# Optimization experiments

Hardware: AMD Instinct MI355X
Metric: run time of the kernel (lower is better)

## Reference

```python
"""Hybrid decoder layer (Hymba-style parallel head groups) with two causal token mixers.

Per layer: RMSNorm -> ONE combined input projection whose columns are partitioned into
  [q | k | v | z_attn]  for the MoBA block-sparse attention group (16 heads x 128)
  [h | B | C | z_conv]  for the short gated convolution group (16 channel groups x 128)
The attention group uses T5 relative-position bias (table shared across layers).
Each group output is multiplied by a SiLU gate of its own width (Mamba-block style widening),
the two group outputs are concatenated and mapped by ONE output projection, then added to the
residual stream. A final RMSNorm follows the stack.

Inputs:
  x           (BATCH, SEQ, D_MODEL)
  norm_gain   (DEPTH, D_MODEL)
  w_in        (DEPTH, D_MODEL, 4*ATTN_W + 4*CONV_W)
  conv_w      (DEPTH, CONV_WIDTH, CONV_W)
  w_out       (DEPTH, ATTN_W + CONV_W, D_MODEL)
  rel_bias    (NUM_BUCKETS, N_ATTN_HEADS)   shared by all layers
  final_gain  (D_MODEL,)
Output: (BATCH, SEQ, D_MODEL)
"""
import math
import jax
import jax.numpy as jnp
from jax import lax

D_MODEL = 4096
BATCH = 1
SEQ = 8192
DEPTH = 1

MIX_W = D_MODEL
HEAD_DIM = 128
ATTN_W = MIX_W // 2
CONV_W = MIX_W - ATTN_W
N_ATTN_HEADS = ATTN_W // HEAD_DIM
BLOCK = 256
TOPK = 3
QCHUNK = 32
CONV_WIDTH = 3
NUM_BUCKETS = 32
MAX_DISTANCE = 128
EPS = 1e-6
PROJ_W = 4 * ATTN_W + 4 * CONV_W


def rmsnorm(x, g):
    xf = x.astype(jnp.float32)
    y = xf * lax.rsqrt(jnp.mean(xf * xf, axis=-1, keepdims=True) + EPS)
    return (y * g.astype(jnp.float32)).astype(x.dtype)


def rel_bucket(dist):
    """T5 unidirectional bucket of distance q_pos - k_pos (negative -> bucket 0, masked anyway)."""
    n = jnp.maximum(dist, 0)
    max_exact = NUM_BUCKETS // 2
    nf = jnp.maximum(n, 1).astype(jnp.float32)
    large = max_exact + (jnp.log(nf / max_exact) / math.log(MAX_DISTANCE / max_exact)
                         * (NUM_BUCKETS - max_exact)).astype(jnp.int32)
    large = jnp.minimum(large, NUM_BUCKETS - 1)
    return jnp.where(n < max_exact, n, large)


def moba_attention(q, k, v, rel_bias):
    """q, k, v: (B, S, H, Dh). Causal MoBA: top-k fully-past blocks by q.mean(k) + own block."""
    B, S, H, Dh = q.shape
    nb = -(-S // BLOCK)
    s_pad = nb * BLOCK
    pad = ((0, 0), (0, s_pad - S), (0, 0), (0, 0))
    kp = jnp.pad(k, pad)
    vp = jnp.pad(v, pad)
    kb = kp.reshape(B, nb, BLOCK, H, Dh)
    vb = vp.reshape(B, nb, BLOCK, H, Dh)
    kmean = jnp.mean(kb.astype(jnp.float32), axis=2)

    pos = jnp.arange(S)
    qblk = pos // BLOCK
    gate = jnp.einsum('bshd,bnhd->bhsn', q.astype(jnp.float32), kmean)
    past = jnp.arange(nb)[None, :] < qblk[:, None]
    gate = jnp.where(past[None, None], gate, -jnp.inf)
    k_eff = min(TOPK, nb)
    _, sel = lax.top_k(gate, k_eff)
    valid = jnp.arange(k_eff)[None, :] < qblk[:, None]

    kbh = kb.transpose(0, 3, 1, 2, 4)
    vbh = vb.transpose(0, 3, 1, 2, 4)
    bias_tab = rel_bias.T.astype(jnp.float32)
    b_i = jnp.arange(B)[:, None, None, None]
    h_i = jnp.arange(H)[None, :, None, None]
    kin = jnp.arange(BLOCK)
    scale = Dh ** -0.5

    def chunk(c):
        start = c * QCHUNK
        qpos = start + jnp.arange(QCHUNK)
        q_c = lax.dynamic_slice_in_dim(q, start, QCHUNK, 1)
        sel_c = lax.dynamic_slice_in_dim(sel, start, QCHUNK, 2)
        val_c = lax.dynamic_slice_in_dim(valid, start, QCHUNK, 0)
        k_sel = kbh[b_i, h_i, sel_c]
        v_sel = vbh[b_i, h_i, sel_c]
        kpos = sel_c[..., None] * BLOCK + kin
        dist = qpos[None, None, :, None, None] - kpos
        bias_s = bias_tab[h_i[..., None], rel_bucket(dist)]
        l_sel = jnp.einsum('bqhd,bhqnkd->bhqnk', q_c, k_sel).astype(jnp.float32) * scale + bias_s
        l_sel = jnp.where(val_c[None, None, :, :, None], l_sel, -jnp.inf)
        own = start // BLOCK
        k_own = lax.dynamic_slice_in_dim(kp, own * BLOCK, BLOCK, 1)
        v_own = lax.dynamic_slice_in_dim(vp, own * BLOCK, BLOCK, 1)
        dist_o = qpos[:, None] - (own * BLOCK + kin)[None, :]
        bias_o = bias_tab[:, rel_bucket(dist_o)]
        l_own = jnp.einsum('bqhd,bkhd->bhqk', q_c, k_own).astype(jnp.float32) * scale + bias_o[None]
        l_own = jnp.where((dist_o >= 0)[None, None], l_own, -jnp.inf)
        logits = jnp.concatenate([l_sel.reshape(B, H, QCHUNK, k_eff * BLOCK), l_own], axis=-1)
        p = jax.nn.softmax(logits, axis=-1).astype(v.dtype)
        p_sel = p[..., :k_eff * BLOCK].reshape(B, H, QCHUNK, k_eff, BLOCK)
        p_own = p[..., k_eff * BLOCK:]
        return (jnp.einsum('bhqnk,bhqnkd->bqhd', p_sel, v_sel)
                + jnp.einsum('bhqk,bkhd->bqhd', p_own, v_own))

    out = lax.map(chunk, jnp.arange(S // QCHUNK))
    return jnp.moveaxis(out, 0, 1).reshape(B, S, H, Dh)


def short_conv(u, w):
    """Causal depthwise conv over positions. u: (B, S, C), w: (CONV_WIDTH, C)."""
    S = u.shape[1]
    up = jnp.pad(u, ((0, 0), (CONV_WIDTH - 1, 0), (0, 0)))
    y = up[:, 0:S] * w[0]
    for j in range(1, CONV_WIDTH):
        y = y + up[:, j:j + S] * w[j]
    return y


def setup_inputs(seed: int = 0) -> dict:
    key = jax.random.key(seed)
    ks = jax.random.split(key, 8)
    x = jax.random.normal(ks[0], (BATCH, SEQ, D_MODEL), jnp.float32)
    norm_gain = 1.0 + 0.02 * jax.random.normal(ks[1], (DEPTH, D_MODEL), jnp.float32)
    w_in = jax.random.normal(ks[2], (DEPTH, D_MODEL, PROJ_W), jnp.float32) * D_MODEL ** -0.5
    conv_w = jax.random.normal(ks[3], (DEPTH, CONV_WIDTH, CONV_W), jnp.float32) * CONV_WIDTH ** -0.5
    w_out = jax.random.normal(ks[4], (DEPTH, ATTN_W + CONV_W, D_MODEL), jnp.float32) * (ATTN_W + CONV_W) ** -0.5
    rel_bias = 0.5 * jax.random.normal(ks[5], (NUM_BUCKETS, N_ATTN_HEADS), jnp.float32)
    final_gain = 1.0 + 0.02 * jax.random.normal(ks[6], (D_MODEL,), jnp.float32)
    return {"x": x, "norm_gain": norm_gain, "w_in": w_in, "conv_w": conv_w,
            "w_out": w_out, "rel_bias": rel_bias, "final_gain": final_gain}


def reference(x, norm_gain, w_in, conv_w, w_out, rel_bias, final_gain):
    B, S, _ = x.shape
    split_at = [ATTN_W, 2 * ATTN_W, 3 * ATTN_W, 4 * ATTN_W,
                4 * ATTN_W + CONV_W, 4 * ATTN_W + 2 * CONV_W, 4 * ATTN_W + 3 * CONV_W]
    h = x
    for l in range(DEPTH):
        u = rmsnorm(h, norm_gain[l])
        proj = jnp.einsum('bsd,df->bsf', u, w_in[l])
        q, k, v, z_a, hc, b_gate, c_gate, z_c = jnp.split(proj, split_at, axis=-1)
        q = q.reshape(B, S, N_ATTN_HEADS, HEAD_DIM)
        k = k.reshape(B, S, N_ATTN_HEADS, HEAD_DIM)
        v = v.reshape(B, S, N_ATTN_HEADS, HEAD_DIM)
        attn = moba_attention(q, k, v, rel_bias).reshape(B, S, ATTN_W) * jax.nn.silu(z_a)
        conv = b_gate * short_conv(c_gate * hc, conv_w[l]) * jax.nn.silu(z_c)
        mixed = jnp.concatenate([attn, conv], axis=-1)
        h = h + jnp.einsum('bsf,fd->bsd', mixed, w_out[l])
    return rmsnorm(h, final_gain)
```

## Files before the change

### kernel.hip

```cpp
#include <hip/hip_runtime.h>
#include <cstdio>
#include <cstdint>
#include <cmath>

#ifndef MK_DOUBLE
#define MK_DOUBLE -1
#endif
#ifndef MK_N_LAUNCHES
#define MK_N_LAUNCHES 1
#endif

#define LAS __attribute__((address_space(3)))
#define GAS __attribute__((address_space(1)))
typedef unsigned short bf16_t;
typedef short bf16x8 __attribute__((ext_vector_type(8)));
typedef short s16x4 __attribute__((ext_vector_type(4)));
typedef float f32x4 __attribute__((ext_vector_type(4)));
typedef float f32x16 __attribute__((ext_vector_type(16)));
typedef unsigned u32x4 __attribute__((ext_vector_type(4)));
typedef unsigned u32x2 __attribute__((ext_vector_type(2)));
typedef float f32x2_t __attribute__((ext_vector_type(2)));
typedef __bf16 bf16x2_t __attribute__((ext_vector_type(2)));

constexpr int HSQ = 8192 + 16;
constexpr int SEQ = 8192, DM = 4096, PW = 16384, AW = 2048, NH = 16, HD = 128, BLK = 256, NB = 32;
constexpr int COL_Q = 0, COL_K = 2048, COL_V = 4096, COL_ZA = 6144, COL_HC = 8192, COL_BG = 10240, COL_CG = 12288, COL_ZC = 14336;
constexpr float EPS = 1e-6f;
constexpr float LOG2E = 1.4426950408889634f;
constexpr float QK_C = 0.08838834764831845f * LOG2E / 8.f;

__device__ __forceinline__ unsigned cvtpk(float lo, float hi) { f32x2_t v = {lo, hi}; bf16x2_t b = __builtin_convertvector(v, bf16x2_t); return __builtin_bit_cast(unsigned, b); }
__device__ __forceinline__ float bf_lo(unsigned w) { return __uint_as_float(w << 16); }
__device__ __forceinline__ float bf_hi(unsigned w) { return __uint_as_float(w & 0xffff0000u); }
__device__ __forceinline__ float silu_f(float z) { return z * __builtin_amdgcn_rcpf(1.f + __builtin_amdgcn_exp2f(-LOG2E * z)); }
__device__ __forceinline__ int hw_lane() { int l; asm volatile("v_mbcnt_lo_u32_b32 %0, -1, 0\n\tv_mbcnt_hi_u32_b32 %0, -1, %0" : "=v"(l)); return l; }
__device__ __forceinline__ int crow(int r, int hi) { return (r & 3) + 8 * (r >> 2) + 4 * hi; }

namespace pg8 {
#define PG8_LAS __attribute__((address_space(3)))
__device__ __forceinline__ void glds16s(const void* sbase, unsigned voff, unsigned lds_dst) {
    unsigned keep;
    asm volatile("s_mov_b32 %0, m0\n\ts_mov_b32 m0, %3\n\ts_nop 0\n\tglobal_load_lds_dwordx4 %1, %2\n\ts_mov_b32 m0, %0" : "=&s"(keep) : "v"(voff), "s"(sbase), "s"(lds_dst) : "memory");
}
constexpr int BM = 256, BK = 64, HALF = 128, HTB = HALF * BK * 2, STAGE_BYTES = 8 * HTB, NXCD = 8, WGM = 8;
__host__ __device__ __forceinline__ int lds_byte(int r, int c) { const int st = (r >> 4) * 2 + (c >> 5), rr = r & 15, cc = c & 31, ob = rr * 64 + cc * 2; return st * 1024 + (ob ^ (((ob >> 9) & 1) << 5)); }
__host__ __device__ __forceinline__ void stage_rc(int b, int& R, int& C) { const int st = b / 1024, sb = b % 1024, swz = sb ^ (((sb >> 9) & 1) << 5); R = (st >> 1) * 16 + swz / 64; C = (st & 1) * 32 + (swz % 64) / 2; }
__host__ __device__ __forceinline__ int perm32(int rho) { const int n = rho >> 4, i = rho & 15; return 8 * (i >> 2) + 4 * n + (i & 3); }

struct Unit { int pm, pn; };
struct Gemm { const void* A; const void* Bt; int M, N, pitch, nt; };

struct StaticOrder {
    int nM, nN, nwg, G, c, skip_from, skip_by;
    __host__ __device__ void init(int M, int N, int G_, int c_, int sf = 1 << 30, int sb = 0) { nM = M / BM; nN = N / BM; nwg = nM * nN; G = G_; c = c_; skip_from = sf; skip_by = sb; }
    __host__ __device__ bool next(int i, Unit& u) const {
        const long L = (long)i * G + c; if (L >= nwg) return false;
        int wgid = (int)L; { const int q = nwg / NXCD, r = nwg % NXCD, xcd = wgid % NXCD, off = wgid / NXCD; wgid = (xcd < r ? xcd * (q + 1) : r * (q + 1) + (xcd - r) * q) + off; }
        const int nig = WGM * nN, gid = wgid / nig, fm = gid * WGM, gsz = (nM - fm) < WGM ? (nM - fm) : WGM;
        u.pm = fm + ((wgid % nig) % gsz); u.pn = (wgid % nig) / gsz; if (u.pn >= skip_from) u.pn += skip_by; return true;
    }
    __device__ __forceinline__ void a_ready(const Unit&) const {}
    __device__ __forceinline__ void done(const Unit&) const {}
};

struct EpiProj {
    static constexpr int PERM = 2; static constexpr bool AFTER_DRAIN = false;
    bf16_t* O; int ldc; float* ksum; unsigned char* O8;
    __device__ __forceinline__ void operator()(const f32x4 (&acc)[2][2][4][2], const Unit& u, int wr, int wc, int fr, int fq) const {
        const int row0 = u.pm * BM + wr * 64 + fr; const int col0 = u.pn * BM + wc * 64 + 16 * fq;
        if (u.pn < 8) {
#pragma unroll
        for (int ai = 0; ai < 2; ++ai)
#pragma unroll
            for (int m = 0; m < 4; ++m) { bf16_t* rowp = O + ((size_t)(col0 >> 7) * HSQ + (row0 + ai * HALF + m * 16)) * 128 + (col0 & 127);
#pragma unroll
                for (int bj = 0; bj < 2; ++bj) { const f32x4 v0 = acc[ai][bj][m][0], v1 = acc[ai][bj][m][1];
                    u32x4 w; w.x = cvtpk(v0[0], v0[1]); w.y = cvtpk(v0[2], v0[3]); w.z = cvtpk(v1[0], v1[1]); w.w = cvtpk(v1[2], v1[3]);
                    *(u32x4*)(rowp + bj * 8) = w; } }
        } else {
#define F8C(x) __builtin_amdgcn_fmed3f((x) * 8.f, -448.f, 448.f)
#pragma unroll
        for (int ai = 0; ai < 2; ++ai)
#pragma unroll
            for (int m = 0; m < 4; ++m) { unsigned char* rowp = O8 + ((size_t)((col0 - 2048) >> 7) * HSQ + (row0 + ai * HALF + m * 16)) * 128 + (col0 & 127); u32x4 w;
#pragma unroll
                for (int bj = 0; bj < 2; ++bj) { const f32x4 v0 = acc[ai][bj][m][0], v1 = acc[ai][bj][m][1];
                    int w0 = __builtin_amdgcn_cvt_pk_fp8_f32(F8C(v0[0]), F8C(v0[1]), 0, false); w0 = __builtin_amdgcn_cvt_pk_fp8_f32(F8C(v0[2]), F8C(v0[3]), w0, true);
                    int w1 = __builtin_amdgcn_cvt_pk_fp8_f32(F8C(v1[0]), F8C(v1[1]), 0, false); w1 = __builtin_amdgcn_cvt_pk_fp8_f32(F8C(v1[2]), F8C(v1[3]), w1, true);
                    w[2 * bj] = (unsigned)w0; w[2 * bj + 1] = (unsigned)w1; }
                *(u32x4*)rowp = w; }
#undef F8C
        }
        if (ksum && u.pn >= 8 && u.pn < 16) {
            float* kp = ksum + (size_t)u.pm * 2048 + (u.pn - 8) * BM + wc * 64 + 16 * fq;
#pragma unroll
            for (int bj = 0; bj < 2; ++bj)
#pragma unroll
                for (int n = 0; n < 2; ++n) {
                    f32x4 s = acc[0][bj][0][n];
#pragma unroll
                    for (int m = 1; m < 4; ++m) s += acc[0][bj][m][n];
#pragma unroll
                    for (int m = 0; m < 4; ++m) s += acc[1][bj][m][n];
#pragma unroll
                    for (int j = 0; j < 4; ++j) { float v = s[j]; v += __shfl_xor(v, 1); v += __shfl_xor(v, 2); v += __shfl_xor(v, 4); v += __shfl_xor(v, 8);
                        if (fr == 0) atomicAdd(kp + 8 * bj + 4 * n + j, v); }
                }
        }
    }
};
template <int CTRL> __device__ __forceinline__ float dpp1(float v) { return __builtin_bit_cast(float, __builtin_amdgcn_update_dpp(0, __builtin_bit_cast(int, v), CTRL, 0xf, 0xf, false)); }
template <int CTRL> __device__ __forceinline__ f32x4 dpp_ror(const f32x4 v) { f32x4 r; r.x = dpp1<CTRL>(v.x); r.y = dpp1<CTRL>(v.y); r.z = dpp1<CTRL>(v.z); r.w = dpp1<CTRL>(v.w); return r; }
struct EpiConv {
    static constexpr bool PERM = true, AFTER_DRAIN = false;
    bf16_t* MIXp; const float* cw; float* TH; float* BZT;
    __device__ __forceinline__ void operator()(const f32x4 (&acc)[2][2][4][2], const Unit& u, int wr, int wc, int fr, int fq) const {
        const int ch = u.pn * 64 + wc * 16 + fq * 4;
        const f32x4 w0 = *(const f32x4*)(cw + ch), w1 = *(const f32x4*)(cw + 2048 + ch), w2 = *(const f32x4*)(cw + 4096 + ch);
#pragma unroll
        for (int ai = 0; ai < 2; ++ai) {
            const int strip = u.pm * 4 + ai * 2 + wr;
            f32x4 t[4], r1[4], r2[4];
#pragma unroll
            for (int m = 0; m < 4; ++m) { t[m] = acc[ai][1][m][0] * acc[ai][0][m][0]; r1[m] = dpp_ror<0x121>(t[m]); r2[m] = dpp_ror<0x122>(t[m]); }
#pragma unroll
            for (int m = 0; m < 4; ++m) {
                const f32x4 p1 = m ? r1[m - 1] : (f32x4){0.f, 0.f, 0.f, 0.f}, p2 = m ? r2[m - 1] : (f32x4){0.f, 0.f, 0.f, 0.f};
                f32x4 t1, t2;
#pragma unroll
                for (int j = 0; j < 4; ++j) { t1[j] = fr == 0 ? p1[j] : r1[m][j]; t2[j] = fr < 2 ? p2[j] : r2[m][j]; }
                const f32x4 y = w0 * t2 + w1 * t1 + w2 * t[m]; const f32x4 bg = acc[ai][0][m][1], z = acc[ai][1][m][1];
                u32x2 o; o.x = cvtpk(bg[0] * y[0] * silu_f(z[0]), bg[1] * y[1] * silu_f(z[1])); o.y = cvtpk(bg[2] * y[2] * silu_f(z[2]), bg[3] * y[3] * silu_f(z[3]));
                if (m != 0 || fr >= 2) *(u32x2*)(MIXp + (size_t)(strip * 64 + m * 16 + fr) * DM + AW + ch) = o;
            }
            if (fr >= 14) *(f32x4*)(TH + ((size_t)strip * 2 + (fr - 14)) * 2048 + ch) = t[3];
            if (fr < 2) { float* bz = BZT + (((size_t)strip * 2 + fr) * 3) * 2048 + ch; *(f32x4*)(bz) = acc[ai][0][0][1]; *(f32x4*)(bz + 2048) = acc[ai][1][0][1]; *(f32x4*)(bz + 4096) = t[0]; }
        }
    }
};
struct EpiOut {
    static constexpr bool PERM = false, AFTER_DRAIN = false;
    const float* X; float* out; float* rowss;
    __device__ __forceinline__ void operator()(const f32x4 (&acc)[2][2][4][2], const Unit& u, int wr, int wc, int fr, int fq) const {
        const int col0 = u.pn * BM + wc * 32 + 4 * fq;
#pragma unroll
        for (int ai = 0; ai < 2; ++ai)
#pragma unroll
            for (int m = 0; m < 4; ++m) { const int row = u.pm * BM + ai * HALF + wr * 64 + m * 16 + fr; const size_t off = (size_t)row * DM + col0; float ss = 0.f;
#pragma unroll
                for (int bj = 0; bj < 2; ++bj)
#pragma unroll
                    for (int n = 0; n < 2; ++n) { const f32x4 xv = *(const f32x4*)(X + off + bj * HALF + n * 16); const f32x4 hv = xv + acc[ai][bj][m][n];
                        *(f32x4*)(out + off + bj * HALF + n * 16) = hv; ss += (hv[0] * hv[0] + hv[1] * hv[1]) + (hv[2] * hv[2] + hv[3] * hv[3]); }
                ss += __shfl_xor(ss, 16); ss += __shfl_xor(ss, 32);
                if (fq == 0) rowss[(size_t)row * 64 + u.pn * 4 + wc] = ss; }
    }
};

constexpr int F8_SCALE_W = 0x78787878, F8_SCALE_U = 0x7D7D7D7D;
typedef int v4i_t __attribute__((ext_vector_type(4)));
typedef int v8i_t __attribute__((ext_vector_type(8)));
struct OneUnit { Unit u;
    __device__ __forceinline__ bool next(int i, Unit& o) const { if (i != 0) return false; o = u; return true; }
    __device__ __forceinline__ void a_ready(const Unit&) const {}
    __device__ __forceinline__ void done(const Unit&) const {}
};
struct EpiOutNorm {
    static constexpr bool PERM = false, AFTER_DRAIN = true;
    const float* X; float* out; float* rowss; const float* fg; unsigned* cnt; unsigned* tmo; int pn0; bf16_t* H0; unsigned target;
    __device__ __forceinline__ bf16_t* h0_piece(int pm, int pn, int wr, int wc, int fr, int fq) const { return H0 + ((size_t)(pm * 16 + pn) << 16) + ((wr * 4 + wc) << 13) + ((fq * 16 + fr) << 3); }
    __device__ __forceinline__ void tile_h(f32x4 (&acc)[2][2][4][2], const Unit& u, int wr, int wc, int fr, int fq, bool store) const {
        const int col0 = u.pn * BM + wc * 32 + 4 * fq;
#pragma unroll
        for (int ai = 0; ai < 2; ++ai) {
            const int row0 = u.pm * BM + ai * HALF + wr * 64 + fr;
            f32x4 xv[4][2][2];
#pragma unroll
            for (int m = 0; m < 4; ++m)
#pragma unroll
                for (int bj = 0; bj < 2; ++bj)
#pragma unroll
                    for (int n = 0; n < 2; ++n) xv[m][bj][n] = __builtin_nontemporal_load((const f32x4*)(X + (size_t)(row0 + m * 16) * DM + col0 + bj * HALF + n * 16));
            asm volatile("" ::: "memory");
            float ssv[4];
#pragma unroll
            for (int m = 0; m < 4; ++m) { float ss = 0.f;
#pragma unroll
                for (int bj = 0; bj < 2; ++bj) { u32x4 hb;
#pragma unroll
                    for (int n = 0; n < 2; ++n) { const f32x4 hv = xv[m][bj][n] + acc[ai][bj][m][n]; acc[ai][bj][m][n] = hv;
                        hb[2 * n] = cvtpk(hv[0], hv[1]); hb[2 * n + 1] = cvtpk(hv[2], hv[3]); ss += (hv[0] * hv[0] + hv[1] * hv[1]) + (hv[2] * hv[2] + hv[3] * hv[3]); }
                    if (store) *(u32x4*)(h0_piece(u.pm, u.pn, wr, wc, fr, fq) + (((ai * 4 + m) * 2 + bj) << 9)) = hb; }
                ss += __shfl_xor(ss, 16); ss += __shfl_xor(ss, 32); ssv[m] = ss; }
            if (fq == 0) {
#pragma unroll
                for (int m = 0; m < 4; ++m) __hip_atomic_store(rowss + (size_t)(row0 + m * 16) * 64 + u.pn * 4 + wc, ssv[m], __ATOMIC_RELAXED, __HIP_MEMORY_SCOPE_AGENT); }
            asm volatile("" ::: "memory");
        }
    }
    __device__ __forceinline__ void operator()(const f32x4 (&acc)[2][2][4][2], const Unit& u, int wr, int wc, int fr, int fq) const {
        f32x4 (&a)[2][2][4][2] = const_cast<f32x4 (&)[2][2][4][2]>(acc);
        tile_h(a, u, wr, wc, fr, fq, true);
    }
    __device__ __forceinline__ void fused(f32x4 (&acc)[2][2][4][2], const Unit& u, int wr, int wc, int fr, int fq, PG8_LAS unsigned char* lds, int wid, int lane) const {
        PG8_LAS float* S = (PG8_LAS float*)lds;
        PG8_LAS unsigned* flag = (PG8_LAS unsigned*)(lds + 2048);
        tile_h(acc, u, wr, wc, fr, fq, false);
        asm volatile("s_waitcnt vmcnt(0)" ::: "memory");
        __builtin_amdgcn_s_barrier(); asm volatile("" ::: "memory");
        unsigned* c = cnt + 64 * u.pm;
        if (wid == 0) {
            if (lane == 0) __hip_atomic_fetch_add(c, 1u, __ATOMIC_RELAXED, __HIP_MEMORY_SCOPE_AGENT);
            unsigned spins = 0; bool dead = false;
            while ((unsigned)__builtin_amdgcn_readfirstlane((int)__hip_atomic_load(c, __ATOMIC_RELAXED, __HIP_MEMORY_SCOPE_AGENT)) < target) {
                __builtin_amdgcn_s_sleep(2);
                if (++spins > (1u << 22)) { dead = true; break; } }
            if (lane == 0) { flag[0] = dead ? 1u : 0u; if (dead) __hip_atomic_store(tmo, 1u, __ATOMIC_RELAXED, __HIP_MEMORY_SCOPE_AGENT); }
        }
        asm volatile("s_waitcnt vmcnt(0) lgkmcnt(0)" ::: "memory"); __builtin_amdgcn_s_barrier(); asm volatile("" ::: "memory");
        { const int tid = wid * 64 + lane, row = tid >> 1, hf = tid & 1; const float* rp = rowss + (size_t)(u.pm * BM + row) * 64 + 32 * hf; float s = 0.f;
          { f32x4 v0, v1, v2, v3, v4, v5, v6, v7;
            asm volatile("global_load_dwordx4 %0, %8, off sc1\n\tglobal_load_dwordx4 %1, %8, off offset:16 sc1\n\tglobal_load_dwordx4 %2, %8, off offset:32 sc1\n\tglobal_load_dwordx4 %3, %8, off offset:48 sc1\n\t"
                         "global_load_dwordx4 %4, %8, off offset:64 sc1\n\tglobal_load_dwordx4 %5, %8, off offset:80 sc1\n\tglobal_load_dwordx4 %6, %8, off offset:96 sc1\n\tglobal_load_dwordx4 %7, %8, off offset:112 sc1\n\t"
                         "s_waitcnt vmcnt(0)" : "=&v"(v0), "=&v"(v1), "=&v"(v2), "=&v"(v3), "=&v"(v4), "=&v"(v5), "=&v"(v6), "=&v"(v7) : "v"(rp) : "memory");
            s += (v0[0] + v0[1]) + (v0[2] + v0[3]); s += (v1[0] + v1[1]) + (v1[2] + v1[3]); s += (v2[0] + v2[1]) + (v2[2] + v2[3]); s += (v3[0] + v3[1]) + (v3[2] + v3[3]);
            s += (v4[0] + v4[1]) + (v4[2] + v4[3]); s += (v5[0] + v5[1]) + (v5[2] + v5[3]); s += (v6[0] + v6[1]) + (v6[2] + v6[3]); s += (v7[0] + v7[1]) + (v7[2] + v7[3]); }
          s += __shfl_xor(s, 1);
          if (hf == 0) S[row] = 1.0f / sqrtf(s * (1.f / DM) + 1e-6f); }
        asm volatile("s_waitcnt lgkmcnt(0)" ::: "memory"); __builtin_amdgcn_s_barrier(); asm volatile("" ::: "memory");
        {
            const int col0 = u.pn * BM + wc * 32 + 4 * fq;
            f32x4 g[2][2];
#pragma unroll
            for (int bj = 0; bj < 2; ++bj)
#pragma unroll
                for (int n = 0; n < 2; ++n) g[bj][n] = *(const f32x4*)(fg + col0 + bj * HALF + n * 16);
#pragma unroll
            for (int ai = 0; ai < 2; ++ai)
#pragma unroll
                for (int m = 0; m < 4; ++m) { const int r = ai * HALF + wr * 64 + m * 16 + fr; const float rs = S[r]; const size_t off = (size_t)(u.pm * BM + r) * DM + col0;
#pragma unroll
                    for (int bj = 0; bj < 2; ++bj)
#pragma unroll
                        for (int n = 0; n < 2; ++n) *(f32x4*)(out + off + bj * HALF + n * 16) = acc[ai][bj][m][n] * rs * g[bj][n]; }
        }
        asm volatile("" ::: "memory");
        if (pn0 >= 0) {
            const int col0 = pn0 * BM + wc * 32 + 4 * fq;
            u32x4 hb[2][4][2];
            const bf16_t* hp = h0_piece(u.pm, pn0, wr, wc, fr, fq);
#pragma unroll
            for (int ai = 0; ai < 2; ++ai)
#pragma unroll
                for (int m = 0; m < 4; ++m)
#pragma unroll
                    for (int bj = 0; bj < 2; ++bj) hb[ai][m][bj] = *(const u32x4*)(hp + (((ai * 4 + m) * 2 + bj) << 9));
            f32x4 g[2][2];
#pragma unroll
            for (int bj = 0; bj < 2; ++bj)
#pragma unroll
                for (int n = 0; n < 2; ++n) g[bj][n] = *(const f32x4*)(fg + col0 + bj * HALF + n * 16);
            asm volatile("" ::: "memory");
#pragma unroll
            for (int ai = 0; ai < 2; ++ai)
#pragma unroll
                for (int m = 0; m < 4; ++m) { const int r = ai * HALF + wr * 64 + m * 16 + fr; const float rs = S[r]; const size_t off = (size_t)(u.pm * BM + r) * DM + col0;
#pragma unroll
                    for (int bj = 0; bj < 2; ++bj)
#pragma unroll
                        for (int n = 0; n < 2; ++n) { const u32x4 h4 = hb[ai][m][bj]; const f32x4 hv = (f32x4){bf_lo(h4[2 * n]), bf_hi(h4[2 * n]), bf_lo(h4[2 * n + 1]), bf_hi(h4[2 * n + 1])};
                            *(f32x4*)(out + off + bj * HALF + n * 16) = hv * rs * g[bj][n]; } }
        }
    }
};
template <class Epi, class Sched, bool ALIGN_EPI = false, bool SP2 = false, bool F8 = false, int MIXK = 0>
__device__ __forceinline__ void gemm_phase(PG8_LAS unsigned char* lds, const Gemm g, const Sched& S, const Epi& E, int wid) {
    const int lane = hw_lane(), tid = wid * 64 + lane, wr = wid >> 2, wc = wid & 3, fr = lane & 15, fq = lane >> 4;
    const int pitch = g.pitch, nt = g.nt;
    constexpr int SCALE_A8 = MIXK > 0 ? 0x7B7B7B7B : F8_SCALE_U;
#define PG8_KOFS(t) ((size_t)(t) * 128 + ((MIXK > 0 && (t) >= MIXK) ? 2048 : 0))
    unsigned voffA[2], voffB[2];
#pragma unroll
    for (int i = 0; i < 2; ++i) { int R, C; stage_rc(tid * 16 + i * 8192, R, C); const int Rb = (int)Epi::PERM == 2 ? (64 * (R >> 5) + 16 * ((R >> 2) & 3) + 4 * ((R >> 4) & 1) + (R & 3)) : Epi::PERM ? ((R & ~31) + perm32(R & 31)) : R;
        voffA[i] = (unsigned)(R * pitch + C * 2); voffB[i] = (unsigned)(Rb * pitch + C * 2); }
    const size_t kstep = (size_t)(BK * 2);
    const size_t hstep = (size_t)HALF * pitch;
    const size_t tstep = 2 * hstep;
    const size_t hstepB = (int)Epi::PERM == 2 ? (size_t)8 * pitch : hstep;
    const unsigned ldsb = (unsigned)__builtin_amdgcn_readfirstlane((int)((unsigned)(uintptr_t)lds + (unsigned)wid * 1024u));
    const int aoff = lds_byte(wr * 64 + fr, fq * 8), boff = lds_byte(wc * 32 + fr, fq * 8);
#define PG8_SA(b, h) (((b) * 2 + (h)) * HTB)
#define PG8_SB(b, h) ((4 + (b) * 2 + (h)) * HTB)
#define PG8_STAGE(bufoff, gbase, voff) do { _Pragma("unroll") for (int _i = 0; _i < 2; ++_i) \
        glds16s((const void*)(gbase), (voff)[_i], ldsb + (unsigned)((bufoff) + _i * 8192)); } while (0)
#define PG8_LDA(dst, b, h) do { _Pragma("unroll") for (int m = 0; m < 4; ++m) _Pragma("unroll") for (int k = 0; k < 2; ++k) dst[m][k] = *(const PG8_LAS bf16x8*)(lds + PG8_SA(b, h) + aoff + m * 2048 + k * 1024); } while (0)
#define PG8_LDB(dst, b, h) do { _Pragma("unroll") for (int n = 0; n < 2; ++n) _Pragma("unroll") for (int k = 0; k < 2; ++k) dst[n][k] = *(const PG8_LAS bf16x8*)(lds + PG8_SB(b, h) + boff + n * 2048 + k * 1024); } while (0)
#define PG8_MMA(ai, bj, At, Bt) do { __builtin_amdgcn_s_setprio(1); _Pragma("unroll") for (int k = 0; k < 2; ++k) _Pragma("unroll") for (int m = 0; m < 4; ++m) _Pragma("unroll") for (int n = 0; n < 2; ++n) \
        acc[ai][bj][m][n] = __builtin_amdgcn_mfma_f32_16x16x32_bf16(Bt[n][k], At[m][k], acc[ai][bj][m][n], 0, 0, 0); __builtin_amdgcn_s_setprio(0); } while (0)
#define PG8_CAT(x0, x1) __builtin_shufflevector(__builtin_bit_cast(v4i_t, x0), __builtin_bit_cast(v4i_t, x1), 0, 1, 2, 3, 4, 5, 6, 7)
#define PG8_MMA8(ai, bj, At, Bt) do { __builtin_amdgcn_s_setprio(1); _Pragma("unroll") for (int m = 0; m < 4; ++m) _Pragma("unroll") for (int n = 0; n < 2; ++n) \
        acc[ai][bj][m][n] = __builtin_amdgcn_mfma_scale_f32_16x16x128_f8f6f4(PG8_CAT(Bt[n][0], Bt[n][1]), PG8_CAT(At[m][0], At[m][1]), acc[ai][bj][m][n], 0, 0, 0, F8_SCALE_W, 0, SCALE_A8); __builtin_amdgcn_s_setprio(0); } while (0)
#define PG8_MM(ai, bj, At, Bt) do { if constexpr (F8) PG8_MMA8(ai, bj, At, Bt); else PG8_MMA(ai, bj, At, Bt); } while (0)
#define PG8_WAIT_V(n) asm volatile("s_waitcnt vmcnt(" #n ")" ::: "memory")
#define PG8_WAIT_L(n) asm volatile("s_waitcnt lgkmcnt(" #n ")" ::: "memory")
#define PG8_BAR __builtin_amdgcn_s_barrier()
#define PG8_SCHED __builtin_amdgcn_sched_barrier(0)
    Unit cur, nxt; int ui = 0;
    if (!S.next(0, cur)) return;
    f32x4 acc[2][2][4][2];
#pragma unroll
    for (int a = 0; a < 2; ++a)
#pragma unroll
        for (int b = 0; b < 2; ++b)
#pragma unroll
            for (int m = 0; m < 4; ++m)
#pragma unroll
                for (int n = 0; n < 2; ++n) acc[a][b][m][n] = (f32x4){0.f, 0.f, 0.f, 0.f};
    bf16x8 At[4][2], B0[2][2], B1[2][2];
    const char* cA = (const char*)g.A + (size_t)cur.pm * tstep; const char* cB = (const char*)g.Bt + (size_t)cur.pn * tstep;
    S.a_ready(cur);
    if constexpr (SP2) {
        PG8_STAGE(PG8_SB(0, 0), cB, voffB); PG8_STAGE(PG8_SB(0, 1), cB + hstepB, voffB); PG8_STAGE(PG8_SA(0, 0), cA, voffA); PG8_STAGE(PG8_SA(0, 1), cA + hstep, voffA);
        if (wr == 1) PG8_BAR;
        PG8_WAIT_V(2); PG8_BAR;
        PG8_STAGE(PG8_SB(1, 0), cB + kstep, voffB); PG8_STAGE(PG8_SA(1, 0), cA + kstep, voffA); PG8_STAGE(PG8_SB(1, 1), cB + hstepB + kstep, voffB);
        PG8_WAIT_V(6); PG8_BAR;
    } else {
        PG8_STAGE(PG8_SB(0, 0), cB, voffB); PG8_STAGE(PG8_SA(0, 0), cA, voffA); PG8_STAGE(PG8_SB(0, 1), cB + hstepB, voffB); PG8_STAGE(PG8_SA(0, 1), cA + hstep, voffA);
        if (wr == 1) PG8_BAR;
        PG8_WAIT_V(4); PG8_BAR;
        PG8_STAGE(PG8_SB(1, 0), cB + kstep, voffB); PG8_STAGE(PG8_SA(1, 0), cA + kstep, voffA); PG8_STAGE(PG8_SB(1, 1), cB + hstepB + kstep, voffB);
        PG8_WAIT_V(6); PG8_BAR;
    }
    for (;;) {
        const bool has_next = S.next(ui + 1, nxt);
        const char* nA = has_next ? (const char*)g.A + (size_t)nxt.pm * tstep : cA; const char* nB = has_next ? (const char*)g.Bt + (size_t)nxt.pn * tstep : cB;
        if constexpr (MIXK > 0) {
            static_assert(SP2 && !F8, "mixed K needs the SP2 schedule");
            for (int t = 0; t < MIXK; t += 2) {
            const bool last = (t == nt - 2);
            const char* a1 = cA + PG8_KOFS(t + 1);
            const char* a2 = last ? nA : cA + PG8_KOFS(t + 2); const char* b2 = last ? nB : cB + PG8_KOFS(t + 2);
            const char* a3 = a2 + kstep; const char* b3 = b2 + kstep;
            if (last && has_next) S.a_ready(nxt);
            PG8_LDB(B0, 0, 0); PG8_LDB(B1, 0, 1); PG8_SCHED; PG8_LDA(At, 0, 0); PG8_STAGE(PG8_SA(1, 1), a1 + hstep, voffA);
            PG8_WAIT_V(8); PG8_WAIT_L(0); PG8_BAR; PG8_MMA8(0, 0, At, B0); PG8_MMA8(0, 1, At, B1); PG8_BAR; PG8_SCHED;
            PG8_LDA(At, 0, 1); PG8_STAGE(PG8_SB(0, 0), b2, voffB); PG8_STAGE(PG8_SB(0, 1), b2 + hstepB, voffB); PG8_STAGE(PG8_SA(0, 0), a2, voffA);
            PG8_WAIT_V(8); PG8_WAIT_L(0); PG8_BAR; PG8_MMA8(1, 0, At, B0); PG8_MMA8(1, 1, At, B1); PG8_BAR; PG8_SCHED;
            PG8_LDB(B0, 1, 0); PG8_LDB(B1, 1, 1); PG8_SCHED; PG8_LDA(At, 1, 0); PG8_STAGE(PG8_SA(0, 1), a2 + hstep, voffA);
            PG8_WAIT_V(8); PG8_WAIT_L(0); PG8_BAR; PG8_MMA8(0, 0, At, B0); PG8_MMA8(0, 1, At, B1); PG8_BAR; PG8_SCHED;
            PG8_LDA(At, 1, 1); PG8_STAGE(PG8_SB(1, 0), b3, voffB); PG8_STAGE(PG8_SB(1, 1), b3 + hstepB, voffB); PG8_STAGE(PG8_SA(1, 0), a3, voffA);
            PG8_WAIT_V(8); PG8_WAIT_L(0); PG8_BAR; PG8_MMA8(1, 0, At, B0); PG8_MMA8(1, 1, At, B1); PG8_BAR; PG8_SCHED;
            }
            for (int t = MIXK; t < nt; t += 2) {
            const bool last = (t == nt - 2);
            const char* a1 = cA + PG8_KOFS(t + 1);
            const char* a2 = last ? nA : cA + PG8_KOFS(t + 2); const char* b2 = last ? nB : cB + PG8_KOFS(t + 2);
            const char* a3 = a2 + kstep; const char* b3 = b2 + kstep;
            if (last && has_next) S.a_ready(nxt);
            PG8_LDB(B0, 0, 0); PG8_LDB(B1, 0, 1); PG8_SCHED; PG8_LDA(At, 0, 0); PG8_STAGE(PG8_SA(1, 1), a1 + hstep, voffA);
            PG8_WAIT_V(8); PG8_WAIT_L(0); PG8_BAR; PG8_MMA(0, 0, At, B0); PG8_MMA(0, 1, At, B1); PG8_BAR; PG8_SCHED;
            PG8_LDA(At, 0, 1); PG8_STAGE(PG8_SB(0, 0), b2, voffB); PG8_STAGE(PG8_SB(0, 1), b2 + hstepB, voffB); PG8_STAGE(PG8_SA(0, 0), a2, voffA);
            PG8_WAIT_V(8); PG8_WAIT_L(0); PG8_BAR; PG8_MMA(1, 0, At, B0); PG8_MMA(1, 1, At, B1); PG8_BAR; PG8_SCHED;
            PG8_LDB(B0, 1, 0); PG8_LDB(B1, 1, 1); PG8_SCHED; PG8_LDA(At, 1, 0); PG8_STAGE(PG8_SA(0, 1), a2 + hstep, voffA);
            PG8_WAIT_V(8); PG8_WAIT_L(0); PG8_BAR; PG8_MMA(0, 0, At, B0); PG8_MMA(0, 1, At, B1); PG8_BAR; PG8_SCHED;
            PG8_LDA(At, 1, 1); PG8_STAGE(PG8_SB(1, 0), b3, voffB); PG8_STAGE(PG8_SB(1, 1), b3 + hstepB, voffB); PG8_STAGE(PG8_SA(1, 0), a3, voffA);
            PG8_WAIT_V(8); PG8_WAIT_L(0); PG8_BAR; PG8_MMA(1, 0, At, B0); PG8_MMA(1, 1, At, B1); PG8_BAR; PG8_SCHED;
            }
        } else {
        for (int t = 0; t < nt; t += 2) {
            const bool last = (t == nt - 2);
            const char* a1 = cA + PG8_KOFS(t + 1);
            const char* a2 = last ? nA : cA + PG8_KOFS(t + 2); const char* b2 = last ? nB : cB + PG8_KOFS(t + 2);
            const char* a3 = a2 + kstep; const char* b3 = b2 + kstep;
            if (last && has_next) S.a_ready(nxt);
            if constexpr (SP2) {
            PG8_LDB(B0, 0, 0); PG8_LDB(B1, 0, 1); PG8_SCHED; PG8_LDA(At, 0, 0); PG8_STAGE(PG8_SA(1, 1), a1 + hstep, voffA);
            PG8_WAIT_V(8); PG8_WAIT_L(0); PG8_BAR; PG8_MM(0, 0, At, B0); PG8_MM(0, 1, At, B1); PG8_BAR; PG8_SCHED;
            PG8_LDA(At, 0, 1); PG8_STAGE(PG8_SB(0, 0), b2, voffB); PG8_STAGE(PG8_SB(0, 1), b2 + hstepB, voffB); PG8_STAGE(PG8_SA(0, 0), a2, voffA);
            PG8_WAIT_V(8); PG8_WAIT_L(0); PG8_BAR; PG8_MM(1, 0, At, B0); PG8_MM(1, 1, At, B1); PG8_BAR; PG8_SCHED;
            PG8_LDB(B0, 1, 0); PG8_LDB(B1, 1, 1); PG8_SCHED; PG8_LDA(At, 1, 0); PG8_STAGE(PG8_SA(0, 1), a2 + hstep, voffA);
            PG8_WAIT_V(8); PG8_WAIT_L(0); PG8_BAR; PG8_MM(0, 0, At, B0); PG8_MM(0, 1, At, B1); PG8_BAR; PG8_SCHED;
            PG8_LDA(At, 1, 1); PG8_STAGE(PG8_SB(1, 0), b3, voffB); PG8_STAGE(PG8_SB(1, 1), b3 + hstepB, voffB); PG8_STAGE(PG8_SA(1, 0), a3, voffA);
            PG8_WAIT_V(8); PG8_WAIT_L(0); PG8_BAR; PG8_MM(1, 0, At, B0); PG8_MM(1, 1, At, B1); PG8_BAR; PG8_SCHED;
            } else {
            PG8_LDB(B0, 0, 0); PG8_SCHED; PG8_LDA(At, 0, 0); PG8_STAGE(PG8_SA(1, 1), a1 + hstep, voffA);
            PG8_WAIT_L(8); PG8_BAR; PG8_WAIT_L(0); PG8_MM(0, 0, At, B0); PG8_BAR; PG8_SCHED;
            PG8_LDB(B1, 0, 1); PG8_STAGE(PG8_SB(0, 0), b2, voffB);
            PG8_BAR; PG8_WAIT_L(0); PG8_MM(0, 1, At, B1); PG8_BAR;
            PG8_LDA(At, 0, 1); PG8_STAGE(PG8_SA(0, 0), a2, voffA);
            PG8_BAR; PG8_WAIT_L(0); PG8_MM(1, 0, At, B0); PG8_BAR; PG8_SCHED;
            PG8_STAGE(PG8_SB(0, 1), b2 + hstepB, voffB);
            PG8_WAIT_V(6); PG8_BAR; PG8_MM(1, 1, At, B1); PG8_BAR;
            PG8_LDB(B0, 1, 0); PG8_SCHED; PG8_LDA(At, 1, 0); PG8_STAGE(PG8_SA(0, 1), a2 + hstep, voffA);
            PG8_WAIT_L(8); PG8_BAR; PG8_WAIT_L(0); PG8_MM(0, 0, At, B0); PG8_BAR; PG8_SCHED;
            PG8_LDB(B1, 1, 1); PG8_STAGE(PG8_SB(1, 0), b3, voffB);
            PG8_BAR; PG8_WAIT_L(0); PG8_MM(0, 1, At, B1); PG8_BAR;
            PG8_LDA(At, 1, 1); PG8_STAGE(PG8_SA(1, 0), a3, voffA);
            PG8_BAR; PG8_WAIT_L(0); PG8_MM(1, 0, At, B0); PG8_BAR; PG8_SCHED;
            PG8_STAGE(PG8_SB(1, 1), b3 + hstepB, voffB);
            PG8_WAIT_V(6); PG8_BAR; PG8_MM(1, 1, At, B1); PG8_BAR;
            }
        }
        }
        if constexpr (ALIGN_EPI) { if (wr == 0) PG8_BAR; }
        { const int le = hw_lane();
          if constexpr (!Epi::AFTER_DRAIN) { E(acc, cur, wr, wc, le & 15, le >> 4); S.done(cur); }
          else { if (has_next) { E(acc, cur, wr, wc, le & 15, le >> 4); S.done(cur); } } }
        if (!has_next) break;
#pragma unroll
        for (int a = 0; a < 2; ++a)
#pragma unroll
            for (int b = 0; b < 2; ++b)
#pragma unroll
                for (int m = 0; m < 4; ++m)
#pragma unroll
                    for (int n = 0; n < 2; ++n) acc[a][b][m][n] = (f32x4){0.f, 0.f, 0.f, 0.f};
        cur = nxt; cA = nA; cB = nB; ++ui;
        if constexpr (ALIGN_EPI) { if (wr == 1) PG8_BAR; }
    }
    PG8_WAIT_V(0);
    if constexpr (!ALIGN_EPI) { if (wr == 0) PG8_BAR; }
    PG8_BAR;
    if constexpr (Epi::AFTER_DRAIN) { const int le = hw_lane(); E.fused(acc, cur, wr, wc, le & 15, le >> 4, lds, wid, le); S.done(cur); }
#undef PG8_SA
#undef PG8_SB
#undef PG8_STAGE
#undef PG8_LDA
#undef PG8_LDB
#undef PG8_MMA
#undef PG8_MMA8
#undef PG8_MM
#undef PG8_CAT
#undef PG8_KOFS
#undef PG8_WAIT_V
#undef PG8_WAIT_L
#undef PG8_BAR
#undef PG8_SCHED
}
}

constexpr int NWAVES = 8;
constexpr int N_LAUNCHES = MK_N_LAUNCHES;
constexpr int N_PHASES = 6;

constexpr size_t MiB = 1u << 20;
constexpr size_t WS_CTL = 0, CTL_ZERO_BYTES = 64 * 1024;
constexpr size_t WS_WIN = 2 * MiB;
constexpr size_t WS_WOUT = 130 * MiB;
constexpr size_t WS_U = 162 * MiB;
constexpr size_t WS_PROJ = 226 * MiB;
constexpr size_t WS_MIX = 482 * MiB;
constexpr size_t WS_PART = 546 * MiB;
constexpr size_t WS_LSE = 674 * MiB;
constexpr size_t WS_KSUM = 676 * MiB;
constexpr size_t WS_LIST = 677 * MiB;
constexpr size_t WS_CNT = 685 * MiB;
constexpr size_t WS_ROWSS = 686 * MiB;
constexpr size_t WS_W8 = 688 * MiB;
constexpr size_t WS_U8 = 720 * MiB;
constexpr size_t WS_TH = 752 * MiB;
constexpr size_t WS_BZT = 754 * MiB;
constexpr size_t WS_KVZ8 = 760 * MiB;
constexpr size_t WS_END = 809 * MiB;
constexpr int CW_BAR = 4096;
constexpr int CW_ITEM = 64;
constexpr int CW_PANEL = 8192;
constexpr int CW_TMO = 2;

constexpr int RING_BYTES = 131072;
constexpr int LDSCTL_OFF = RING_BYTES, MISC_OFF = LDSCTL_OFF + 320;
constexpr int ATT_LUT_OFF = RING_BYTES + 1024;
constexpr int ATT_MISC_OFF = ATT_LUT_OFF + 3072;
constexpr int LDS_BYTES = 147456;

typedef GAS unsigned gu32;
#define RLX_AGENT __ATOMIC_RELAXED, __HIP_MEMORY_SCOPE_AGENT
#define LDS_WAIT() asm volatile("s_waitcnt lgkmcnt(0)" ::: "memory")
#define VM_WAIT() asm volatile("s_waitcnt vmcnt(0)" ::: "memory")

#define XB_TMO      128
#define XB_XCNT(j)  (256  + 64 * (j))
#define XB_XSUB(j)  (1280 + 64 * (j))
#define XB_XGEN(j)  (2304 + 64 * (j))
#define XB_TOP      3328
#define XB_TOPGEN   3392
#define XCD_BAR_WORDS 3456
#define XB_SPIN_CAP (1u << 20)
__device__ __forceinline__ unsigned xb_ld(unsigned* p)              { return __hip_atomic_load(p, __ATOMIC_RELAXED, __HIP_MEMORY_SCOPE_AGENT); }
__device__ __forceinline__ unsigned xb_add(unsigned* p, unsigned v) { return __hip_atomic_fetch_add(p, v, __ATOMIC_RELAXED, __HIP_MEMORY_SCOPE_AGENT); }
__device__ __forceinline__ unsigned xb_xcc_id() { return (unsigned)__builtin_amdgcn_s_getreg((3 << 11) | 20) & 0xFu; }
#define XB_SPIN(cond, bar) do { unsigned _sp = 0; while (cond) { __builtin_amdgcn_s_sleep(1); \
    if ((++_sp & 255u) == 0u) { if (xb_ld(&(bar)[XB_TMO])) break; if (_sp > XB_SPIN_CAP) { atomicAdd(&(bar)[XB_TMO], 1u); break; } } } } while (0)
struct XcdBarrier { unsigned* bar; unsigned x; volatile LAS unsigned* st; };
__device__ __forceinline__ XcdBarrier xcd_barrier_post(unsigned* bar, volatile LAS unsigned* st) {
    XcdBarrier b; b.bar = bar; b.x = xb_xcc_id(); b.st = st;
    if (threadIdx.x == 0) (void)xb_add(&bar[XB_XCNT(b.x)], 1u);
    return b;
}
__device__ __forceinline__ void xcd_barrier_complete(unsigned* bar, unsigned x, unsigned& nloc, unsigned& nx) {
    const unsigned G = gridDim.x * gridDim.y * gridDim.z;
    unsigned sum, cnt, mine, sp = 0u;
    for (;;) {
        sum = 0u; cnt = 0u; mine = 0u;
#pragma unroll
        for (unsigned j = 0; j < 16; ++j) { const unsigned c = xb_ld(&bar[XB_XCNT(j)]); sum += c; cnt += (c > 0u) ? 1u : 0u; mine = (j == x) ? c : mine; }
        if (sum == G) break;
        __builtin_amdgcn_s_sleep(1);
        if ((++sp & 255u) == 0u) { if (xb_ld(&bar[XB_TMO])) break; if (sp > XB_SPIN_CAP) { atomicAdd(&bar[XB_TMO], 1u); break; } }
    }
    nloc = mine > 0u ? mine : 1u; nx = cnt > 0u ? cnt : 1u;
}
__device__ __forceinline__ void xcd_barrier(const XcdBarrier& b) {
    asm volatile("s_waitcnt vmcnt(0)" ::: "memory");
    __syncthreads();
    if (threadIdx.x == 0) {
        unsigned* bar = b.bar;
        __builtin_amdgcn_s_waitcnt(0);
        unsigned nloc = b.st[0], nx = b.st[1];
        if (nloc == 0u) { xcd_barrier_complete(bar, b.x, nloc, nx); b.st[0] = nloc; b.st[1] = nx; }
        const unsigned old = xb_add(&bar[XB_XSUB(b.x)], 1u);
        const unsigned gen = old / nloc;
        if (old + 1u == (gen + 1u) * nloc) {
            __builtin_amdgcn_fence(__ATOMIC_RELEASE, "agent");
            asm volatile("s_waitcnt vmcnt(0)" ::: "memory");
            const unsigned og = xb_add(&bar[XB_TOP], 1u);
            asm volatile("buffer_inv sc1" ::: "memory");
            const unsigned tg = og / nx;
            if (og + 1u == (tg + 1u) * nx) xb_add(&bar[XB_TOPGEN], 1u);
            else XB_SPIN(xb_ld(&bar[XB_TOPGEN]) == tg, bar);
            asm volatile("s_waitcnt vmcnt(0)" ::: "memory");
        } else {
            asm volatile("buffer_inv sc1" ::: "memory");
            XB_SPIN(xb_ld(&bar[XB_TOPGEN]) == gen, bar);
            asm volatile("s_waitcnt vmcnt(0)" ::: "memory");
        }
    }
    __syncthreads();
}

struct Frame {
    LAS unsigned char* lds;
    volatile LAS unsigned* MISC;
    unsigned* ctl;
    int wave, vcu, G;
    const float *x, *ng, *w_in, *conv_w, *w_out, *rel_bias, *fg; float* out;
    bf16_t *WinT, *WoutT, *U, *PROJ, *MIX, *PART; unsigned char *W8, *U8, *KVZ8; float *TH, *BZT; float *LSE, *KSUM, *ROWSS; unsigned short* LIST; int* CNT;
};

__device__ __forceinline__ float wave_sum(float v) {
#pragma unroll
    for (int o = 1; o < 64; o <<= 1) v += __shfl_xor(v, o);
    return v;
}

__device__ __forceinline__ int hperm(int d) { return 32 * (d >> 5) + 16 * ((d >> 2) & 1) + 4 * ((d >> 3) & 3) + (d & 3); }
__device__ __forceinline__ void p0_tile_load(f32x4 (&v)[8], const float* W, int N, int kb, int nb, int wave, int lane) {
    const float* src = W + (size_t)(64 * kb + 8 * wave) * N + 256 * nb + 4 * lane;
#pragma unroll
    for (int i = 0; i < 8; ++i) v[i] = __builtin_nontemporal_load((const f32x4*)(src + (size_t)i * N));
}
template <bool KPERM, bool CPERM> __device__ __forceinline__ void p0_tile_store(const f32x4 (&v)[8], bf16_t* WT, int kb, int nb, LAS unsigned* T, int tid, int wave, int lane) {
#pragma unroll
    for (int ii = 0; ii < 4; ++ii) { const int kp = 4 * wave + ii; u32x4 d;
        d.x = cvtpk(v[2 * ii][0], v[2 * ii + 1][0]); d.y = cvtpk(v[2 * ii][1], v[2 * ii + 1][1]); d.z = cvtpk(v[2 * ii][2], v[2 * ii + 1][2]); d.w = cvtpk(v[2 * ii][3], v[2 * ii + 1][3]);
        *(LAS u32x4*)(T + kp * 256 + ((4 * lane) ^ (wave << 2))) = d; }
    LDS_WAIT(); __syncthreads();
#pragma unroll
    for (int i = 0; i < 4; ++i) { const int idx = tid + 512 * i, n = idx >> 3, c = idx & 7; u32x4 o;
        const LAS unsigned* tp = T + (4 * c) * 256 + (n ^ (c << 2));
        o.x = tp[0]; o.y = tp[256]; o.z = tp[512]; o.w = tp[768];
        int R = 256 * nb + n; if (CPERM) { const int q = R - 8192, kind = q >> 11, chn = q & 2047, cl = chn & 63; R = 8192 + 256 * (chn >> 6) + 128 * (kind >> 1) + 32 * (cl >> 4) + 8 * ((cl >> 2) & 3) + 4 * (kind & 1) + (cl & 3); }
        bf16_t* rowp = WT + (size_t)R * 4096;
        if (KPERM) { const int kp = 128 * (kb >> 1) + 16 * (2 * (kb & 1) + (c >> 2)) + 4 * (c & 3); *(u32x2*)(rowp + kp) = (u32x2){o.x, o.y}; *(u32x2*)(rowp + kp + 64) = (u32x2){o.z, o.w}; }
        else *(u32x4*)(rowp + 64 * kb + 8 * c) = o; }
    LDS_WAIT(); __syncthreads();
}
template <bool WOUT> __device__ __forceinline__ void p0_tile_store_f8(const f32x4 (&v)[8], unsigned char* W8, int kb, int nb8, LAS unsigned* T, int tid, int wave, int lane) {
#pragma unroll
    for (int q2 = 0; q2 < 2; ++q2) { const int kq = 2 * wave + q2; u32x4 d;
#pragma unroll
        for (int c = 0; c < 4; ++c) {
#define W8C(x) __builtin_amdgcn_fmed3f((x) * 128.f, -448.f, 448.f)
            int w32 = __builtin_amdgcn_cvt_pk_fp8_f32(W8C(v[4 * q2][c]), W8C(v[4 * q2 + 1][c]), 0, false); w32 = __builtin_amdgcn_cvt_pk_fp8_f32(W8C(v[4 * q2 + 2][c]), W8C(v[4 * q2 + 3][c]), w32, true); d[c] = (unsigned)w32;
#undef W8C
        }
        *(LAS u32x4*)(T + kq * 256 + ((4 * lane) ^ (((kq >> 2) & 3) << 3))) = d; }
    LDS_WAIT(); __syncthreads();
#pragma unroll
    for (int i = 0; i < 2; ++i) { const int idx = tid + 512 * i, n = idx >> 2, c = idx & 3; u32x4 o;
        const LAS unsigned* tp = T + (4 * c) * 256 + (n ^ (c << 3));
        o.x = tp[0]; o.y = tp[256]; o.z = tp[512]; o.w = tp[768];
        if (WOUT) {
            unsigned char* rowp = W8 + (size_t)(256 * nb8 + n) * 8192 + 128 * (kb >> 1) + 32 * (2 * (kb & 1) + (c >> 1)) + 8 * (c & 1);
            *(u32x2*)(rowp) = (u32x2){o.x, o.z}; *(u32x2*)(rowp + 16) = (u32x2){o.y, o.w};
        } else {
        int R = 256 * nb8 + n; if (R >= COL_ZA) R = (R & ~127) + hperm(R & 127);
        *(u32x4*)(W8 + (size_t)R * 4096 + 64 * kb + 16 * c) = o; } }
    LDS_WAIT(); __syncthreads();
}
__device__ __forceinline__ void p0_decode(int it, const float* w_in, const float* w_out, bf16_t* WinT, bf16_t* WoutT, const float*& W, int& N, bf16_t*& WT, int& kb, int& nb) {
    if (it < 4096) { W = w_in; N = PW; WT = WinT; nb = it & 63; kb = it >> 6; }
    else { const int r = it - 4096; W = w_out; N = DM; WT = WoutT; nb = r & 15; kb = r >> 4; }
}
__device__ __forceinline__ void p0_tile_out(const f32x4 (&v)[8], Frame& F, bf16_t* WT, int kb, int nb, LAS unsigned* T, int tid, int lane) {
    if (WT == F.WinT && nb < 32) p0_tile_store_f8<false>(v, F.W8, kb, nb, T, tid, F.wave, lane);
    else if (WT == F.WoutT && kb < 32) p0_tile_store_f8<true>(v, (unsigned char*)F.WoutT, kb, nb, T, tid, F.wave, lane);
    else if (WT == F.WinT) p0_tile_store<false, true>(v, WT, kb, nb, T, tid, F.wave, lane);
    else p0_tile_store<false, false>(v, WT, kb, nb, T, tid, F.wave, lane);
}
__device__ __forceinline__ void p0_prologue(Frame& F) {
    const int lane = hw_lane(), tid = F.wave * 64 + lane;
    { const int gt = F.vcu * 512 + tid, NT = F.G * 512; for (int i = gt; i < NB * 2048 / 4; i += NT) ((f32x4*)F.KSUM)[i] = (f32x4){0.f, 0.f, 0.f, 0.f}; }
    {
        LAS unsigned* T = (LAS unsigned*)F.lds;
        constexpr int NIT = 4096;
        f32x4 va[8], vb[8]; const float* W; int N, kb, nb; bf16_t* WT;
        int it = F.vcu;
        if (it < NIT) { p0_decode(it, F.w_in, F.w_out, F.WinT, F.WoutT, W, N, WT, kb, nb); p0_tile_load(va, W, N, kb, nb, F.wave, lane); }
        while (it < NIT) {
            const float* W2; int N2, kb2, nb2; bf16_t* WT2; const int it2 = it + F.G;
            if (it2 < NIT) { p0_decode(it2, F.w_in, F.w_out, F.WinT, F.WoutT, W2, N2, WT2, kb2, nb2); p0_tile_load(vb, W2, N2, kb2, nb2, F.wave, lane); }
            p0_tile_out(va, F, WT, kb, nb, T, tid, lane);
            it = it2; if (it >= NIT) break;
            const int it3 = it + F.G;
            if (it3 < NIT) { p0_decode(it3, F.w_in, F.w_out, F.WinT, F.WoutT, W, N, WT, kb, nb); p0_tile_load(va, W, N, kb, nb, F.wave, lane); }
            p0_tile_out(vb, F, WT2, kb2, nb2, T, tid, lane);
            it = it3;
        }
    }
    {
        const int gw = F.vcu * NWAVES + F.wave, NGW = F.G * NWAVES;
        for (int row = gw; row < SEQ; row += NGW) {
            const f32x4* xr = (const f32x4*)(F.x + (size_t)row * DM) + lane; f32x4 v[16]; float ss = 0.f;
#pragma unroll
            for (int j = 0; j < 16; ++j) { v[j] = __builtin_nontemporal_load(xr + 64 * j); ss += (v[j][0] * v[j][0] + v[j][1] * v[j][1]) + (v[j][2] * v[j][2] + v[j][3] * v[j][3]); }
            const float rstd = 1.0f / sqrtf(wave_sum(ss) * (1.f / DM) + EPS);
            const f32x4* gr = (const f32x4*)F.ng + lane; u32x2* o8 = (u32x2*)(F.U + (size_t)row * DM) + lane; unsigned* o4 = (unsigned*)(F.U8 + (size_t)row * DM) + lane;
#pragma unroll
            for (int j = 0; j < 16; ++j) { const f32x4 g = gr[64 * j]; const float u0 = v[j][0] * rstd * g[0], u1 = v[j][1] * rstd * g[1], u2 = v[j][2] * rstd * g[2], u3 = v[j][3] * rstd * g[3];
                u32x2 w; w.x = cvtpk(u0, u1); w.y = cvtpk(u2, u3); o8[64 * j] = w;

#define U8C(x) __builtin_amdgcn_fmed3f((x) * 4.f, -448.f, 448.f)
                int w8 = __builtin_amdgcn_cvt_pk_fp8_f32(U8C(u0), U8C(u1), 0, false); w8 = __builtin_amdgcn_cvt_pk_fp8_f32(U8C(u2), U8C(u3), w8, true); o4[64 * j] = (unsigned)w8; }
#undef U8C
        }
    }
}

#define TOP_BETTER(v, i, w, k) ((v) > (w) || ((v) == (w) && (i) < (k)))
#define TOP_INSERT(v, i) do { if (TOP_BETTER(v, i, v0, i0)) { v2 = v1; i2 = i1; v1 = v0; i1 = i0; v0 = (v); i0 = (i); } \
    else if (TOP_BETTER(v, i, v1, i1)) { v2 = v1; i2 = i1; v1 = (v); i1 = (i); } else if (TOP_BETTER(v, i, v2, i2)) { v2 = (v); i2 = (i); } } while (0)
__device__ __forceinline__ void p2_route(Frame& F) {
    const int lane = hw_lane(), tid = F.wave * 64 + lane;
    LAS int* lcnt = (LAS int*)F.lds;
    const int r32 = lane & 31, hi = lane >> 5;
    for (int u = F.vcu; u < NH * (NB - 1); u += F.G) {
        const int h = u & 15, qb = 1 + (u >> 4);
        if (tid < 32) lcnt[tid] = 0;
        __syncthreads();
        bf16x8 khi[8], klo[8], q[8];
        const float* kp = F.KSUM + (size_t)r32 * 2048 + h * HD + 8 * hi;
        const int ql = 32 * F.wave + r32, s = qb * BLK + ql;
        const bf16_t* qp = F.PROJ + ((size_t)h * HSQ + s) * HD + 8 * hi;
#pragma unroll
        for (int st = 0; st < 8; ++st) {
            const f32x4 a = *(const f32x4*)(kp + 16 * st), b = *(const f32x4*)(kp + 16 * st + 4);
            float f[8] = {a[0], a[1], a[2], a[3], b[0], b[1], b[2], b[3]}; u32x4 wh, wl; unsigned hh[4], ll[4];
#pragma unroll
            for (int e = 0; e < 4; ++e) { const float x0 = f[2 * e] * (1.f / 256.f), x1 = f[2 * e + 1] * (1.f / 256.f); const unsigned w = cvtpk(x0, x1); hh[e] = w; ll[e] = cvtpk(x0 - bf_lo(w), x1 - bf_hi(w)); }
            wh = (u32x4){hh[0], hh[1], hh[2], hh[3]}; wl = (u32x4){ll[0], ll[1], ll[2], ll[3]};
            khi[st] = __builtin_bit_cast(bf16x8, wh); klo[st] = __builtin_bit_cast(bf16x8, wl);
            q[st] = *(const bf16x8*)(qp + 16 * st);
        }
        f32x16 acc; for (int r = 0; r < 16; ++r) acc[r] = 0.f;
#pragma unroll
        for (int st = 0; st < 8; ++st) { acc = __builtin_amdgcn_mfma_f32_32x32x16_bf16(khi[st], q[st], acc, 0, 0, 0); acc = __builtin_amdgcn_mfma_f32_32x32x16_bf16(klo[st], q[st], acc, 0, 0, 0); }
        float v0 = -INFINITY, v1 = -INFINITY, v2 = -INFINITY; int i0 = 64, i1 = 65, i2 = 66;
#pragma unroll
        for (int r = 0; r < 16; ++r) { const int blk = crow(r, hi); const float v = (blk < qb) ? acc[r] : -INFINITY; TOP_INSERT(v, blk); }
        { const float p0 = __shfl_xor(v0, 32), p1 = __shfl_xor(v1, 32), p2 = __shfl_xor(v2, 32); const int j0 = __shfl_xor(i0, 32), j1 = __shfl_xor(i1, 32), j2 = __shfl_xor(i2, 32);
          TOP_INSERT(p0, j0); TOP_INSERT(p1, j1); TOP_INSERT(p2, j2); }
        const int nv = qb < 3 ? qb : 3;
        if (hi == 0) {
            const int sel[3] = {i0, i1, i2};
#pragma unroll
            for (int r = 0; r < 3; ++r) if (r < nv) { const int n = sel[r]; const int pos = __hip_atomic_fetch_add(lcnt + n, 1, __ATOMIC_RELAXED, __HIP_MEMORY_SCOPE_WORKGROUP);
                F.LIST[(((size_t)h * NB + n) * NB + qb) * BLK + pos] = (unsigned short)(s | (r << 13)); }
        }
        LDS_WAIT(); __syncthreads();
        if (tid < qb) F.CNT[((size_t)h * NB + tid) * NB + qb] = lcnt[tid];
        __syncthreads();
    }
}

template <bool GENERAL>
__device__ __forceinline__ void att_tile(const LAS unsigned char* Kl, const LAS unsigned char* Vl, const LAS float* lutp, float c31, int nkt,
                                         const bf16x8 (&qr)[8], int r32_, int hi_, int lane_, float& m_out, float& l_out, f32x16 (&o)[4]) {
    const int lane = hw_lane(), r32 = lane & 31, hi = lane >> 5;
    (void)r32_; (void)hi_; (void)lane_;
    float m = 0.f, l = 0.f;
#pragma unroll
    for (int d0 = 0; d0 < 4; ++d0) for (int r = 0; r < 16; ++r) o[d0][r] = 0.f;
    const int X = (r32 & 15) << 4;
    const int i16 = lane & 15, qq = i16 >> 2, pp = i16 & 3, blk = (lane >> 4) & 1;
    int vb[4];
#pragma unroll
    for (int d0 = 0; d0 < 4; ++d0) vb[d0] = 256 * (4 * hi + qq) + 16 * (4 * (d0 ^ qq) + 2 * blk + (pp >> 1)) + 8 * (pp & 1);
    for (int kt = 0; kt < nkt; ++kt) {
        f32x16 p0, p1;
#pragma unroll
        for (int r = 0; r < 16; ++r) { p0[r] = 0.f; p1[r] = 0.f; }
        const LAS unsigned char* kr = Kl + 256 * (64 * kt + r32);
#pragma unroll
        for (int st = 0; st < 8; ++st) {
            const int cb = (32 * st + 16 * hi) ^ X;
            const bf16x8 a0 = *(const LAS bf16x8*)(kr + cb), a1 = *(const LAS bf16x8*)(kr + 32 * 256 + cb);
            p0 = __builtin_amdgcn_mfma_f32_32x32x16_bf16(a0, qr[st], p0, 0, 0, 0);
            p1 = __builtin_amdgcn_mfma_f32_32x32x16_bf16(a1, qr[st], p1, 0, 0, 0);
        }
        if (GENERAL) {
            const LAS float* lp = lutp - 64 * kt;
#pragma unroll
            for (int r = 0; r < 16; ++r) { const int kk = (r & 3) + 8 * (r >> 2); p0[r] = fmaf(p0[r], QK_C, lp[-kk]) - m; p1[r] = fmaf(p1[r], QK_C, lp[-kk - 32]) - m; }
        } else {
            const float bm = c31 - m;
#pragma unroll
            for (int r = 0; r < 16; ++r) { p0[r] = fmaf(p0[r], QK_C, bm); p1[r] = fmaf(p1[r], QK_C, bm); }
        }
        float pa = __builtin_fmaxf(__builtin_fmaxf(p0[0], p0[1]), p1[0]), pb_ = __builtin_fmaxf(__builtin_fmaxf(p0[2], p0[3]), p1[1]); pa = __builtin_fmaxf(__builtin_fmaxf(pa, p1[2]), p1[3]);
#pragma unroll
        for (int r = 4; r < 16; r += 4) { pa = __builtin_fmaxf(__builtin_fmaxf(pa, p0[r]), p0[r + 1]); pb_ = __builtin_fmaxf(__builtin_fmaxf(pb_, p0[r + 2]), p0[r + 3]);
            pa = __builtin_fmaxf(__builtin_fmaxf(pa, p1[r]), p1[r + 1]); pb_ = __builtin_fmaxf(__builtin_fmaxf(pb_, p1[r + 2]), p1[r + 3]); }
        float pmax = __builtin_fmaxf(pa, pb_);
        { auto rr = __builtin_amdgcn_permlane32_swap(__float_as_uint(pmax), __float_as_uint(pmax), false, false); pmax = fmaxf(__uint_as_float(rr[0]), __uint_as_float(rr[1])); }
        if (kt == 0 || __any(pmax > 8.f)) {
            const float dl = kt == 0 ? pmax : fmaxf(pmax, 0.f);
            m += dl;
#pragma unroll
            for (int r = 0; r < 16; ++r) { p0[r] -= dl; p1[r] -= dl; }
            if (kt > 0) {
                const float alpha = __builtin_amdgcn_exp2f(-dl);
                l *= alpha;
#pragma unroll
                for (int d0 = 0; d0 < 4; ++d0) for (int r = 0; r < 16; ++r) o[d0][r] *= alpha;
            }
        }
        float ps = 0.f;
#pragma unroll
        for (int r = 0; r < 16; ++r) { p0[r] = __builtin_amdgcn_exp2f(p0[r]); p1[r] = __builtin_amdgcn_exp2f(p1[r]); ps += p0[r] + p1[r]; }
        l += ps;
        bf16x8 pb[4];
#pragma unroll
        for (int s2 = 0; s2 < 2; ++s2) {
            u32x4 w0 = {cvtpk(p0[8 * s2], p0[8 * s2 + 1]), cvtpk(p0[8 * s2 + 2], p0[8 * s2 + 3]), cvtpk(p0[8 * s2 + 4], p0[8 * s2 + 5]), cvtpk(p0[8 * s2 + 6], p0[8 * s2 + 7])};
            u32x4 w1 = {cvtpk(p1[8 * s2], p1[8 * s2 + 1]), cvtpk(p1[8 * s2 + 2], p1[8 * s2 + 3]), cvtpk(p1[8 * s2 + 4], p1[8 * s2 + 5]), cvtpk(p1[8 * s2 + 6], p1[8 * s2 + 7])};
            pb[s2] = __builtin_bit_cast(bf16x8, w0); pb[2 + s2] = __builtin_bit_cast(bf16x8, w1);
        }
        const LAS unsigned char* vt = Vl + 256 * 64 * kt;
#pragma unroll
        for (int d0 = 0; d0 < 4; ++d0)
#pragma unroll
            for (int ks = 0; ks < 4; ++ks) {
                const LAS unsigned char* vp = vt + vb[d0] + 256 * 16 * ks;
                const s16x4 lo4 = __builtin_bit_cast(s16x4, __builtin_amdgcn_ds_read_tr16_b64_v4i16((LAS s16x4*)(vp)));
                const s16x4 hi4 = __builtin_bit_cast(s16x4, __builtin_amdgcn_ds_read_tr16_b64_v4i16((LAS s16x4*)(vp + 256 * 8)));
                const bf16x8 va = __builtin_shufflevector(lo4, hi4, 0, 1, 2, 3, 4, 5, 6, 7);
                o[d0] = __builtin_amdgcn_mfma_f32_32x32x16_bf16(va, pb[ks], o[d0], 0, 0, 0);
            }
    }
    m_out = m; l_out = l;
}

__device__ __forceinline__ void att_stage_kv(Frame& F, int h, int j, LAS unsigned char* Kl, LAS unsigned char* Vl, LAS float* lut) {
    const int tid = F.wave * 64 + hw_lane();
    const unsigned char* kg = F.KVZ8 + ((size_t)h * HSQ + j * BLK) * HD; const unsigned char* vg = kg + (size_t)NH * HSQ * HD;
    u32x4 kv[4], vv[4];
#pragma unroll
    for (int i = 0; i < 4; ++i) { const int p = tid + 512 * i, row = p >> 3, c8 = p & 7; kv[i] = *(const u32x4*)(kg + row * 128 + 16 * c8); vv[i] = *(const u32x4*)(vg + row * 128 + 16 * c8); }
    for (int i = tid; i < 768; i += 512) {
        const int dist = i - 255; float v;
        if (dist < 0) v = -INFINITY;
        else { int b; if (dist < 16) b = dist; else { b = 16 + (int)(logf((float)dist * (1.f / 16.f)) / logf(8.f) * 16.f); b = b > 31 ? 31 : b; }
               v = F.rel_bias[b * NH + h] * LOG2E; }
        lut[i] = v;
    }
#define F8TOBF(x, lo, hi_) do { const f32x2_t a_ = __builtin_amdgcn_cvt_pk_f32_fp8((int)(x), false), b_ = __builtin_amdgcn_cvt_pk_f32_fp8((int)(x), true); lo = cvtpk(a_[0], a_[1]); hi_ = cvtpk(b_[0], b_[1]); } while (0)
#pragma unroll
    for (int i = 0; i < 4; ++i) { const int p = tid + 512 * i, row = p >> 3, c8 = p & 7;
        u32x4 k0, k1, v0, v1;
        F8TOBF(kv[i].x, k0.x, k0.y); F8TOBF(kv[i].y, k0.z, k0.w); F8TOBF(kv[i].z, k1.x, k1.y); F8TOBF(kv[i].w, k1.z, k1.w);
        F8TOBF(vv[i].x, v0.x, v0.y); F8TOBF(vv[i].y, v0.z, v0.w); F8TOBF(vv[i].z, v1.x, v1.y); F8TOBF(vv[i].w, v1.z, v1.w);
        *(LAS u32x4*)(Kl + 256 * row + ((16 * (2 * c8)) ^ ((row & 15) << 4))) = k0; *(LAS u32x4*)(Kl + 256 * row + ((16 * (2 * c8 + 1)) ^ ((row & 15) << 4))) = k1;
        *(LAS u32x4*)(Vl + 256 * row + 16 * ((2 * c8) ^ ((row & 3) << 2))) = v0; *(LAS u32x4*)(Vl + 256 * row + 16 * ((2 * c8 + 1) ^ ((row & 3) << 2))) = v1; }
#undef F8TOBF
}

constexpr int TG = 16;
constexpr int ATT_TAB_OFF = RING_BYTES + 4608;
constexpr int ATT_NT_OFF = ATT_TAB_OFF + 2304;
struct TileMeta { int s, slot, dbase, valid; };
__device__ __forceinline__ void p3_fetch(Frame& F, int h, int j, int t, int n, const LAS int* pre, int r32, int hi, TileMeta& mt, bf16x8 (&q)[8]) {
    const int e0 = 32 * t + r32; mt.valid = e0 < n ? 1 : 0; const int e = mt.valid ? e0 : n - 1;
    int lo = 0, hh = 32;
#pragma unroll
    for (int it = 0; it < 5; ++it) { const int mid = (lo + hh) >> 1; if (pre[mid] <= e) lo = mid; else hh = mid; }
    const int qb = lo;
    const unsigned ent = F.LIST[(((size_t)h * NB + j) * NB + qb) * BLK + (e - pre[qb])];
    mt.s = ent & 8191; mt.slot = ent >> 13; mt.dbase = mt.s - j * BLK;
    const bf16_t* qp = F.PROJ + ((size_t)h * HSQ + mt.s) * HD + 8 * hi;
#pragma unroll
    for (int st = 0; st < 8; ++st) q[st] = *(const bf16x8*)(qp + 16 * st);
}
__device__ __forceinline__ void p3_compute_store(Frame& F, int h, const LAS unsigned char* Kl, const LAS unsigned char* Vl, const LAS float* lut, float c31,
                                                 const TileMeta& mt, const bf16x8 (&qr)[8], int r32, int hi, int lane) {
    f32x16 o[4]; float m, l;
    const int dbc = mt.dbase < 511 ? mt.dbase : 511;
    const bool general = !__all(mt.dbase >= 368);
    if (general) att_tile<true>(Kl, Vl, lut + (dbc + 255 - 4 * hi), c31, 4, qr, r32, hi, lane, m, l, o);
    else att_tile<false>(Kl, Vl, lut, c31, 4, qr, r32, hi, lane, m, l, o);
    { auto rr = __builtin_amdgcn_permlane32_swap(__float_as_uint(l), __float_as_uint(l), false, false); l = __uint_as_float(rr[0]) + __uint_as_float(rr[1]); }
    const float inv = 1.0f / l;
    if (mt.valid) {
        unsigned char* op = (unsigned char*)F.PART + (((size_t)h * HSQ + mt.s) * 4 + mt.slot) * HD + 16 * hi;
        const float sc = inv * (16.f / 8.f);
#pragma unroll
        for (int d0 = 0; d0 < 4; ++d0) { u32x4 w;
#pragma unroll
            for (int q4 = 0; q4 < 4; ++q4) { int x = __builtin_amdgcn_cvt_pk_fp8_f32(__builtin_amdgcn_fmed3f(o[d0][4 * q4] * sc, -448.f, 448.f), __builtin_amdgcn_fmed3f(o[d0][4 * q4 + 1] * sc, -448.f, 448.f), 0, false);
                x = __builtin_amdgcn_cvt_pk_fp8_f32(__builtin_amdgcn_fmed3f(o[d0][4 * q4 + 2] * sc, -448.f, 448.f), __builtin_amdgcn_fmed3f(o[d0][4 * q4 + 3] * sc, -448.f, 448.f), x, true); w[q4] = (unsigned)x; }
            *(u32x4*)(op + 32 * d0) = w; }
        if (hi == 0) F.LSE[((size_t)h * SEQ + mt.s) * 4 + mt.slot] = m + __log2f(l);
    }
}
__device__ __forceinline__ void p3a_selected(Frame& F, int cw_item) {
    const int lane = hw_lane(), tid = F.wave * 64 + lane;
    LAS unsigned char* Kl = F.lds; LAS unsigned char* Vl = F.lds + 65536;
    LAS float* lut = (LAS float*)(F.lds + ATT_LUT_OFF);
    LAS int* misc = (LAS int*)(F.lds + ATT_MISC_OFF);
    LAS int* prefix = (LAS int*)(F.lds + ATT_TAB_OFF); LAS int* ntile = (LAS int*)(F.lds + ATT_NT_OFF);
    const int r32 = lane & 31, hi = lane >> 5;
    {
        const int p = tid, h = p & 15, j = p >> 4;
        const int* c = F.CNT + ((size_t)h * NB + j) * NB; int n = 0;
#pragma unroll
        for (int q4 = 0; q4 < 8; ++q4) { const u32x4 v = *(const u32x4*)(c + 4 * q4);
            n += (4 * q4 + 0 > j ? (int)v.x : 0) + (4 * q4 + 1 > j ? (int)v.y : 0) + (4 * q4 + 2 > j ? (int)v.z : 0) + (4 * q4 + 3 > j ? (int)v.w : 0); }
        const int tiles = (n + 31) >> 5, groups = (tiles + TG - 1) / TG;
        int incl = groups;
#pragma unroll
        for (int o = 1; o < 64; o <<= 1) { const int y = __shfl_up(incl, o); if (lane >= o) incl += y; }
        if (lane == 63) misc[8 + F.wave] = incl;
        LDS_WAIT(); __syncthreads();
        int base = 0;
#pragma unroll
        for (int w2 = 0; w2 < 8; ++w2) if (w2 < F.wave) base += misc[8 + w2];
        prefix[p + 1] = base + incl; if (p == 0) prefix[0] = 0; ntile[p] = tiles;
        LDS_WAIT(); __syncthreads();
    }
    const int NITEMS = prefix[512];
    int nxt_item = 0;
    if (tid == 0) nxt_item = (int)__hip_atomic_fetch_add(F.ctl + cw_item, 1u, RLX_AGENT);
    for (;;) {
        if (tid == 0) misc[0] = nxt_item;
        LDS_WAIT(); __syncthreads();
        const int qi = __builtin_amdgcn_readfirstlane(misc[0]);
        constexpr int NCV = 256;
        const int NTOT = NITEMS + NCV;
        if (qi >= NTOT) break;
        if (tid == 0) nxt_item = (int)__hip_atomic_fetch_add(F.ctl + cw_item, 1u, RLX_AGENT);
        const int cvb = (int)(((long)qi * NCV) / NTOT), cva = (int)(((long)(qi + 1) * NCV) / NTOT);
        if (cva > cvb) {
            LAS unsigned* T = (LAS unsigned*)F.lds;
            const int lane2 = hw_lane(), tid2 = F.wave * 64 + lane2;
            for (int q = 0; q < 4; ++q) { const int r = 4 * cvb + q, nb = r & 15, kb = r >> 4; f32x4 v[8];
                p0_tile_load(v, F.w_out, DM, kb, nb, F.wave, lane2); p0_tile_out(v, F, F.WoutT, kb, nb, T, tid2, lane2); }
            continue;
        }
        const int item = qi - cvb;
        int plo = 0, phi = 512;
#pragma unroll
        for (int it = 0; it < 9; ++it) { const int mid = (plo + phi) >> 1; if (prefix[mid] <= item) plo = mid; else phi = mid; }
        const int p = __builtin_amdgcn_readfirstlane(plo), g = item - __builtin_amdgcn_readfirstlane(prefix[plo]);
        const int h = p & 15, j = p >> 4;
        if (F.wave == 0) {
            const int ln = hw_lane();
            int v = 0; if (ln < 32 && ln > j) v = F.CNT[((size_t)h * NB + j) * NB + ln];
            int incl = v;
#pragma unroll
            for (int o = 1; o < 32; o <<= 1) { const int y = __shfl_up(incl, o); if (ln >= o) incl += y; }
            if (ln < 32) misc[17 + ln] = incl; if (ln == 0) misc[16] = 0;
        }
        att_stage_kv(F, h, j, Kl, Vl, lut);
        LDS_WAIT(); __syncthreads();
        const LAS int* pre = misc + 16;
        const int n = pre[32];
        const float c31 = F.rel_bias[31 * NH + h] * LOG2E;
        const int t_end = (g * TG + TG) < ntile[p] ? (g * TG + TG) : ntile[p];
        int t = g * TG + F.wave;
        for (; t < t_end; t += NWAVES) { TileMeta mA; bf16x8 qA[8]; p3_fetch(F, h, j, t, n, pre, r32, hi, mA, qA); p3_compute_store(F, h, Kl, Vl, lut, c31, mA, qA, r32, hi, lane); }
        __syncthreads();
    }
}

__device__ __forceinline__ void p3b_own_combine(Frame& F) {
    const int lane = hw_lane(), tid = F.wave * 64 + lane;
    LAS unsigned char* Kl = F.lds; LAS unsigned char* Vl = F.lds + 65536;
    LAS float* lut = (LAS float*)(F.lds + ATT_LUT_OFF);
    const int r32 = lane & 31, hi = lane >> 5;
    for (int p = F.vcu; p < NH * NB; p += F.G) {
        const int h = p & 15, qb = p >> 4;
        att_stage_kv(F, h, qb, Kl, Vl, lut);
        LDS_WAIT(); __syncthreads();
        const int ql = 32 * F.wave + r32, s = qb * BLK + ql;
        bf16x8 qr[8];
        const bf16_t* qp = F.PROJ + ((size_t)h * HSQ + s) * HD + 8 * hi;
#pragma unroll
        for (int st = 0; st < 8; ++st) qr[st] = *(const bf16x8*)(qp + 16 * st);
        const f32x4 L = *(const f32x4*)(F.LSE + ((size_t)h * SEQ + s) * 4);
        f32x16 o[4]; float m, l;
        att_tile<true>(Kl, Vl, lut + (ql + 255 - 4 * hi), 0.f, (F.wave >> 1) + 1, qr, r32, hi, lane, m, l, o);
        { auto rr = __builtin_amdgcn_permlane32_swap(__float_as_uint(l), __float_as_uint(l), false, false); l = __uint_as_float(rr[0]) + __uint_as_float(rr[1]); }
        const int nv = qb < 3 ? qb : 3;
        const float lse_own = m + __log2f(l);
        float M = lse_own;
#pragma unroll
        for (int r = 0; r < 3; ++r) if (r < nv) M = fmaxf(M, L[r]);
        float w[3]; float wo = __builtin_amdgcn_exp2f(lse_own - M); float wsum = wo;
#pragma unroll
        for (int r = 0; r < 3; ++r) { w[r] = (r < nv) ? __builtin_amdgcn_exp2f(L[r] - M) : 0.f; wsum += w[r]; }
        const float iw = 1.0f / wsum; wo = wo * iw / (l * 8.f);
#pragma unroll
        for (int r = 0; r < 3; ++r) w[r] *= iw * (1.f / 16.f);
        const unsigned char* pp = (const unsigned char*)F.PART + (((size_t)h * HSQ + s) * 4) * HD + 16 * hi;
        const unsigned char* zp = F.KVZ8 + ((size_t)(2 * NH + h) * HSQ + s) * HD + 16 * hi;
#pragma unroll
        for (int d0 = 0; d0 < 4; ++d0) for (int e = 0; e < 16; ++e) o[d0][e] *= wo;
#pragma unroll
        for (int r = 0; r < 3; ++r) if (r < nv) {
            u32x4 pv[4];
#pragma unroll
            for (int d0 = 0; d0 < 4; ++d0) pv[d0] = *(const u32x4*)(pp + r * HD + 32 * d0);
#pragma unroll
            for (int d0 = 0; d0 < 4; ++d0)
#pragma unroll
                for (int q4 = 0; q4 < 4; ++q4) { const int x = (int)pv[d0][q4]; const f32x2_t lo = __builtin_amdgcn_cvt_pk_f32_fp8(x, false), hi2 = __builtin_amdgcn_cvt_pk_f32_fp8(x, true);
                    o[d0][4 * q4 + 0] += w[r] * lo[0]; o[d0][4 * q4 + 1] += w[r] * lo[1]; o[d0][4 * q4 + 2] += w[r] * hi2[0]; o[d0][4 * q4 + 3] += w[r] * hi2[1]; }
        }
        {
            u32x4 zv[4];
#pragma unroll
            for (int d0 = 0; d0 < 4; ++d0) zv[d0] = *(const u32x4*)(zp + 32 * d0);
            unsigned char* mp8 = (unsigned char*)F.MIX + (size_t)s * (2 * DM) + h * HD + 16 * hi;
#define MIX8(v, zz) __builtin_amdgcn_fmed3f((v) * silu_f((zz) * 0.125f) * 16.f, -448.f, 448.f)
#pragma unroll
            for (int d0 = 0; d0 < 4; ++d0) { u32x4 ov;
#pragma unroll
                for (int q4 = 0; q4 < 4; ++q4) { const int zx = (int)zv[d0][q4]; const f32x2_t zl = __builtin_amdgcn_cvt_pk_f32_fp8(zx, false), zh = __builtin_amdgcn_cvt_pk_f32_fp8(zx, true);
                    int w0 = __builtin_amdgcn_cvt_pk_fp8_f32(MIX8(o[d0][4 * q4], zl[0]), MIX8(o[d0][4 * q4 + 1], zl[1]), 0, false);
                    w0 = __builtin_amdgcn_cvt_pk_fp8_f32(MIX8(o[d0][4 * q4 + 2], zh[0]), MIX8(o[d0][4 * q4 + 3], zh[1]), w0, true); ov[q4] = (unsigned)w0; }
                *(u32x4*)(mp8 + 32 * d0) = ov; }
#undef MIX8
        }
        __syncthreads();
    }
}

__device__ __forceinline__ void p4_mix(Frame& F) {
    const int lane = hw_lane(), tid = F.wave * 64 + lane;
    const int gt = F.vcu * 512 + tid, NT = F.G * 512;
    for (int idx = gt; idx < 128 * 2 * 512; idx += NT) {
        const int ch = 4 * (idx & 511), rr = (idx >> 9) & 1, st = idx >> 10;
        const float* bz = F.BZT + (((size_t)st * 2 + rr) * 3) * 2048 + ch;
        const f32x4 bg = *(const f32x4*)bz, z = *(const f32x4*)(bz + 2048), t0 = *(const f32x4*)(bz + 4096);
        const f32x4 zero = {0.f, 0.f, 0.f, 0.f};
        const f32x4 p63 = st ? *(const f32x4*)(F.TH + ((size_t)(st - 1) * 2 + 1) * 2048 + ch) : zero;
        const f32x4 p62 = st ? *(const f32x4*)(F.TH + ((size_t)(st - 1) * 2 + 0) * 2048 + ch) : zero;
        const f32x4 own0 = *(const f32x4*)(F.BZT + (((size_t)st * 2 + 0) * 3 + 2) * 2048 + ch);
        const f32x4 t1 = rr ? own0 : p63, t2 = rr ? p63 : p62;
        const f32x4 w0 = *(const f32x4*)(F.conv_w + ch), w1 = *(const f32x4*)(F.conv_w + 2048 + ch), w2 = *(const f32x4*)(F.conv_w + 4096 + ch);
        const f32x4 y = w0 * t2 + w1 * t1 + w2 * t0;
        u32x2 o; o.x = cvtpk(bg[0] * y[0] * silu_f(z[0]), bg[1] * y[1] * silu_f(z[1])); o.y = cvtpk(bg[2] * y[2] * silu_f(z[2]), bg[3] * y[3] * silu_f(z[3]));
        *(u32x2*)(F.MIX + (size_t)(st * 64 + rr) * DM + AW + ch) = o;
    }
}

__device__ __forceinline__ void p6_final(Frame& F) {
    const int lane = hw_lane(), tid = F.wave * 64 + lane;
    const int gw = F.vcu * NWAVES + F.wave, NGW = F.G * NWAVES;
    for (int row = gw; row < SEQ; row += NGW) {
        const float ss = wave_sum(F.ROWSS[(size_t)row * 64 + lane]);
        const float rstd = 1.0f / sqrtf(ss * (1.f / DM) + EPS);
        f32x4* orow = (f32x4*)(F.out + (size_t)row * DM) + lane; const f32x4* gr = (const f32x4*)F.fg + lane;
        f32x4 v[16];
#pragma unroll
        for (int j = 0; j < 16; ++j) v[j] = orow[64 * j];
#pragma unroll
        for (int j = 0; j < 16; ++j) { const f32x4 g = gr[64 * j]; f32x4 r; r[0] = v[j][0] * rstd * g[0]; r[1] = v[j][1] * rstd * g[1]; r[2] = v[j][2] * rstd * g[2]; r[3] = v[j][3] * rstd * g[3]; orow[64 * j] = r; }
    }
}

struct Args { const float* x; const float* ng; const float* w_in; const float* conv_w; const float* w_out; const float* rel_bias; const float* fg; float* out; unsigned char* ws; int ph_lo, ph_hi; };
__global__ void __launch_bounds__(NWAVES * 64, 2) mk_fwd(Args args) {
    extern __shared__ __attribute__((aligned(16))) unsigned char lds[];
    Frame F;
    F.lds = (LAS unsigned char*)lds;
    F.MISC = (volatile LAS unsigned*)(F.lds + MISC_OFF);
    F.wave = __builtin_amdgcn_readfirstlane((int)(threadIdx.x >> 6));
    F.G = gridDim.x; { const int bx = blockIdx.x; F.vcu = (F.G % 8 == 0) ? (bx % 8) * (F.G / 8) + bx / 8 : bx; }
    unsigned char* ws = args.ws;
    F.ctl = (unsigned*)(ws + WS_CTL);
    F.x = args.x; F.ng = args.ng; F.w_in = args.w_in; F.conv_w = args.conv_w; F.w_out = args.w_out; F.rel_bias = args.rel_bias; F.fg = args.fg; F.out = args.out;
    F.WinT = (bf16_t*)(ws + WS_WIN); F.WoutT = (bf16_t*)(ws + WS_WOUT); F.U = (bf16_t*)(ws + WS_U); F.PROJ = (bf16_t*)(ws + WS_PROJ); F.MIX = (bf16_t*)(ws + WS_MIX); F.PART = (bf16_t*)(ws + WS_PART);
    F.W8 = ws + WS_W8; F.U8 = ws + WS_U8; F.KVZ8 = ws + WS_KVZ8; F.TH = (float*)(ws + WS_TH); F.BZT = (float*)(ws + WS_BZT);
    F.LSE = (float*)(ws + WS_LSE); F.KSUM = (float*)(ws + WS_KSUM); F.ROWSS = (float*)(ws + WS_ROWSS); F.LIST = (unsigned short*)(ws + WS_LIST); F.CNT = (int*)(ws + WS_CNT);
    for (int u = threadIdx.x; u < (LDS_BYTES - LDSCTL_OFF) / 4; u += NWAVES * 64) ((LAS unsigned*)(F.lds + LDSCTL_OFF))[u] = 0u;
    __syncthreads();
    XcdBarrier bar; bar.bar = F.ctl + CW_BAR; bar.x = 0; bar.st = nullptr;
    if (N_LAUNCHES == 1) bar = xcd_barrier_post(F.ctl + CW_BAR, F.MISC + 8);
#define GRID_BAR() do { if (N_LAUNCHES == 1) xcd_barrier(bar); } while (0)
    const int lo = args.ph_lo, hi = args.ph_hi;
#define IN(k) (lo <= (k) && (k) < hi)
#define BOTH(k) (IN(k) && IN((k) + 1))
    if (IN(0)) { p0_prologue(F); if (BOTH(0)) GRID_BAR(); }
    if (IN(1)) {
        {
            pg8::Gemm g{F.U8, F.W8, SEQ, 8192, 4096, 32}; pg8::StaticOrder S; S.init(SEQ, 8192, F.G, (int)blockIdx.x);
            pg8::EpiProj E{F.PROJ, AW, F.KSUM, F.KVZ8};
            pg8::gemm_phase<pg8::EpiProj, pg8::StaticOrder, true, true, true>(F.lds, g, S, E, F.wave);
        }
        {
            pg8::Gemm g{F.U, F.WinT + (size_t)8192 * DM, SEQ, 8192, 8192, 64}; pg8::StaticOrder S; S.init(SEQ, 8192, F.G, (int)blockIdx.x);
            pg8::EpiConv E{F.MIX, F.conv_w, F.TH, F.BZT};
            pg8::gemm_phase<pg8::EpiConv, pg8::StaticOrder, true, true, false>(F.lds, g, S, E, F.wave);
        }
        if (BOTH(1)) GRID_BAR();
    }
    if (IN(2)) { p2_route(F); if (BOTH(2)) GRID_BAR(); }
    if (IN(3)) { p3a_selected(F, CW_ITEM); if (BOTH(3)) GRID_BAR(); }
    if (IN(4)) { p3b_own_combine(F); p4_mix(F); if (BOTH(4)) GRID_BAR(); }
    if (IN(5)) {
        pg8::Gemm g{F.MIX, F.WoutT, SEQ, DM, 8192, 48};
        pg8::StaticOrder S; S.init(SEQ, DM, F.G, (int)blockIdx.x);
        pg8::Unit u0, u1; const bool two = S.next(0, u0) && S.next(1, u1) && !S.next(2, u1) && S.next(1, u1) && u0.pm == u1.pm;
        if (F.G == 256) {
            const int c = (int)blockIdx.x, xcd = c & 7, off = c >> 3;
            for (int r = 0; r < 2; ++r) {
                pg8::OneUnit S1; S1.u.pm = 8 * (xcd >> 1) + 4 * r + (off & 3); S1.u.pn = 8 * (xcd & 1) + (off >> 2);
                pg8::EpiOutNorm E{F.x, F.out, F.ROWSS, F.fg, F.ctl + CW_PANEL, F.ctl + CW_TMO, -1, F.PART, 16u};
                pg8::gemm_phase<pg8::EpiOutNorm, pg8::OneUnit, true, true, false, 16>(F.lds, g, S1, E, F.wave);
                __syncthreads();
            }
        } else if (two) {
            pg8::EpiOutNorm E{F.x, F.out, F.ROWSS, F.fg, F.ctl + CW_PANEL, F.ctl + CW_TMO, u0.pn, F.PART, 8u};
            pg8::gemm_phase<pg8::EpiOutNorm, pg8::StaticOrder, true, true, false, 16>(F.lds, g, S, E, F.wave);
        } else {
            pg8::EpiOut E{F.x, F.out, F.ROWSS};
            pg8::gemm_phase<pg8::EpiOut, pg8::StaticOrder, true, true, false, 16>(F.lds, g, S, E, F.wave);
            GRID_BAR(); p6_final(F);
        }
    }
#undef IN
#undef BOTH
}

extern "C" void kernel_launch(void* const* d_in, const int* in_sizes, int n_in, void* d_out, int out_size, void* d_ws, size_t ws_size, hipStream_t stream) {
    static int grid = 0;
    if (grid == 0) {
        if (n_in != 7 || in_sizes[0] != SEQ * DM || out_size != SEQ * DM || ws_size < WS_END) {
            fprintf(stderr, "kernel_launch: unexpected shapes (n_in %d, in0 %d, out %d, ws %zu); nothing launched\n", n_in, n_in > 0 ? in_sizes[0] : -1, out_size, ws_size); grid = -1; return; }
        int dev = 0, cus = 0, per_cu = 0;
        if (hipGetDevice(&dev) != hipSuccess || hipDeviceGetAttribute(&cus, hipDeviceAttributeMultiprocessorCount, dev) != hipSuccess) { fprintf(stderr, "kernel_launch: device query failed\n"); grid = -1; return; }
        if (hipFuncSetAttribute((const void*)mk_fwd, hipFuncAttributeMaxDynamicSharedMemorySize, LDS_BYTES) != hipSuccess) { fprintf(stderr, "kernel_launch: hipFuncSetAttribute failed\n"); grid = -1; return; }
        if (hipOccupancyMaxActiveBlocksPerMultiprocessor(&per_cu, (const void*)mk_fwd, NWAVES * 64, LDS_BYTES) != hipSuccess || per_cu < 1) {
            fprintf(stderr, "kernel_launch: occupancy query reports %d workgroups per CU\n", per_cu); (void)hipGetLastError(); grid = -1; return; }
        grid = cus;
    }
    if (grid < 0) return;
    (void)hipMemsetAsync((char*)d_ws + WS_CTL, 0, CTL_ZERO_BYTES, stream);
    Args a{};
    a.x = (const float*)d_in[0]; a.ng = (const float*)d_in[1]; a.w_in = (const float*)d_in[2]; a.conv_w = (const float*)d_in[3]; a.w_out = (const float*)d_in[4];
    a.rel_bias = (const float*)d_in[5]; a.fg = (const float*)d_in[6]; a.out = (float*)d_out; a.ws = (unsigned char*)d_ws;
    if (N_LAUNCHES == 1) { a.ph_lo = 0; a.ph_hi = N_PHASES; hipLaunchKernelGGL(mk_fwd, dim3(grid), dim3(NWAVES * 64), LDS_BYTES, stream, a); }
    else { for (int p = 0; p < N_PHASES; ++p) { a.ph_lo = p; a.ph_hi = p + 1; hipLaunchKernelGGL(mk_fwd, dim3(grid), dim3(NWAVES * 64), LDS_BYTES, stream, a); } }
}
```

Baseline: 1.032 ms.

## Fold residual add into out-GEMM K-loop, defer RMSNorm scaling, reorder GEMM phases

```diff
diff --git a/kernel.hip b/kernel.hip
--- a/kernel.hip
+++ b/kernel.hip
@@ -48,12 +48,12 @@
 __host__ __device__ __forceinline__ int perm32(int rho) { const int n = rho >> 4, i = rho & 15; return 8 * (i >> 2) + 4 * n + (i & 3); }
 
 struct Unit { int pm, pn; };
-struct Gemm { const void* A; const void* Bt; int M, N, pitch, nt; };
+struct Gemm { const void* A; const void* Bt; int M, N, pitch, nt; const void* X = nullptr; };
 
 struct StaticOrder {
     int nM, nN, nwg, G, c, skip_from, skip_by;
-    __host__ __device__ void init(int M, int N, int G_, int c_, int sf = 1 << 30, int sb = 0) { nM = M / BM; nN = N / BM; nwg = nM * nN; G = G_; c = c_; skip_from = sf; skip_by = sb; }
-    __host__ __device__ bool next(int i, Unit& u) const {
+    __host__ __device__ __forceinline__ void init(int M, int N, int G_, int c_, int sf = 1 << 30, int sb = 0) { nM = M / BM; nN = N / BM; nwg = nM * nN; G = G_; c = c_; skip_from = sf; skip_by = sb; }
+    __host__ __device__ __forceinline__ bool next(int i, Unit& u) const {
         const long L = (long)i * G + c; if (L >= nwg) return false;
         int wgid = (int)L; { const int q = nwg / NXCD, r = nwg % NXCD, xcd = wgid % NXCD, off = wgid / NXCD; wgid = (xcd < r ? xcd * (q + 1) : r * (q + 1) + (xcd - r) * q) + off; }
         const int nig = WGM * nN, gid = wgid / nig, fm = gid * WGM, gsz = (nM - fm) < WGM ? (nM - fm) : WGM;
@@ -112,29 +112,40 @@
 template <int CTRL> __device__ __forceinline__ float dpp1(float v) { return __builtin_bit_cast(float, __builtin_amdgcn_update_dpp(0, __builtin_bit_cast(int, v), CTRL, 0xf, 0xf, false)); }
 template <int CTRL> __device__ __forceinline__ f32x4 dpp_ror(const f32x4 v) { f32x4 r; r.x = dpp1<CTRL>(v.x); r.y = dpp1<CTRL>(v.y); r.z = dpp1<CTRL>(v.z); r.w = dpp1<CTRL>(v.w); return r; }
 struct EpiConv {
-    static constexpr bool PERM = true, AFTER_DRAIN = false;
-    bf16_t* MIXp; const float* cw; float* TH; float* BZT;
-    __device__ __forceinline__ void operator()(const f32x4 (&acc)[2][2][4][2], const Unit& u, int wr, int wc, int fr, int fq) const {
+    static constexpr bool PERM = true, AFTER_DRAIN = false, PREFETCH = true;
+    bf16_t* MIXp; const float* cw; float* TH; float* BZT; const float* RSTD;
+    struct Pre { f32x4 w0, w1, w2; float rs[2][4]; };
+    __device__ __forceinline__ void prefetch(Pre& P, const Unit& u, int wr, int wc, int fr, int fq) const {
         const int ch = u.pn * 64 + wc * 16 + fq * 4;
-        const f32x4 w0 = *(const f32x4*)(cw + ch), w1 = *(const f32x4*)(cw + 2048 + ch), w2 = *(const f32x4*)(cw + 4096 + ch);
+        P.w0 = *(const f32x4*)(cw + ch); P.w1 = *(const f32x4*)(cw + 2048 + ch); P.w2 = *(const f32x4*)(cw + 4096 + ch);
+#pragma unroll
+        for (int ai = 0; ai < 2; ++ai)
+#pragma unroll
+            for (int m = 0; m < 4; ++m) P.rs[ai][m] = RSTD[(u.pm * 4 + ai * 2 + wr) * 64 + m * 16 + fr];
+    }
+    __device__ __forceinline__ void operator()(const f32x4 (&acc)[2][2][4][2], const Pre& P, const Unit& u, int wr, int wc, int fr, int fq) const {
+        const int ch = u.pn * 64 + wc * 16 + fq * 4;
+        const f32x4 w0 = P.w0, w1 = P.w1, w2 = P.w2;
 #pragma unroll
         for (int ai = 0; ai < 2; ++ai) {
             const int strip = u.pm * 4 + ai * 2 + wr;
-            f32x4 t[4], r1[4], r2[4];
-#pragma unroll
-            for (int m = 0; m < 4; ++m) { t[m] = acc[ai][1][m][0] * acc[ai][0][m][0]; r1[m] = dpp_ror<0x121>(t[m]); r2[m] = dpp_ror<0x122>(t[m]); }
+            f32x4 t[4], r1[4], r2[4]; float rs[4];
+#pragma unroll
+            for (int m = 0; m < 4; ++m) rs[m] = P.rs[ai][m];
+#pragma unroll
+            for (int m = 0; m < 4; ++m) { t[m] = acc[ai][1][m][0] * acc[ai][0][m][0] * (rs[m] * rs[m]); r1[m] = dpp_ror<0x121>(t[m]); r2[m] = dpp_ror<0x122>(t[m]); }
 #pragma unroll
             for (int m = 0; m < 4; ++m) {
                 const f32x4 p1 = m ? r1[m - 1] : (f32x4){0.f, 0.f, 0.f, 0.f}, p2 = m ? r2[m - 1] : (f32x4){0.f, 0.f, 0.f, 0.f};
                 f32x4 t1, t2;
 #pragma unroll
                 for (int j = 0; j < 4; ++j) { t1[j] = fr == 0 ? p1[j] : r1[m][j]; t2[j] = fr < 2 ? p2[j] : r2[m][j]; }
-                const f32x4 y = w0 * t2 + w1 * t1 + w2 * t[m]; const f32x4 bg = acc[ai][0][m][1], z = acc[ai][1][m][1];
+                const f32x4 y = w0 * t2 + w1 * t1 + w2 * t[m]; const f32x4 bg = acc[ai][0][m][1] * rs[m], z = acc[ai][1][m][1] * rs[m];
                 u32x2 o; o.x = cvtpk(bg[0] * y[0] * silu_f(z[0]), bg[1] * y[1] * silu_f(z[1])); o.y = cvtpk(bg[2] * y[2] * silu_f(z[2]), bg[3] * y[3] * silu_f(z[3]));
                 if (m != 0 || fr >= 2) *(u32x2*)(MIXp + (size_t)(strip * 64 + m * 16 + fr) * DM + AW + ch) = o;
             }
             if (fr >= 14) *(f32x4*)(TH + ((size_t)strip * 2 + (fr - 14)) * 2048 + ch) = t[3];
-            if (fr < 2) { float* bz = BZT + (((size_t)strip * 2 + fr) * 3) * 2048 + ch; *(f32x4*)(bz) = acc[ai][0][0][1]; *(f32x4*)(bz + 2048) = acc[ai][1][0][1]; *(f32x4*)(bz + 4096) = t[0]; }
+            if (fr < 2) { float* bz = BZT + (((size_t)strip * 2 + fr) * 3) * 2048 + ch; *(f32x4*)(bz) = acc[ai][0][0][1] * rs[0]; *(f32x4*)(bz + 2048) = acc[ai][1][0][1] * rs[0]; *(f32x4*)(bz + 4096) = t[0]; }
         }
     }
 };
@@ -167,20 +178,20 @@
 };
 struct EpiOutNorm {
     static constexpr bool PERM = false, AFTER_DRAIN = true;
-    const float* X; float* out; float* rowss; const float* fg; unsigned* cnt; unsigned* tmo; int pn0; bf16_t* H0; unsigned target;
+    const bf16_t* X; float* out; float* rowss; const float* fg; unsigned* cnt; unsigned* tmo; int pn0; bf16_t* H0; unsigned target; bool xin;
     __device__ __forceinline__ bf16_t* h0_piece(int pm, int pn, int wr, int wc, int fr, int fq) const { return H0 + ((size_t)(pm * 16 + pn) << 16) + ((wr * 4 + wc) << 13) + ((fq * 16 + fr) << 3); }
-    __device__ __forceinline__ void tile_h(f32x4 (&acc)[2][2][4][2], const Unit& u, int wr, int wc, int fr, int fq, bool store) const {
+    __device__ __forceinline__ void tile_h(f32x4 (&acc)[2][2][4][2], const Unit& u, int wr, int wc, int fr, int fq, bool store, PG8_LAS float* red = nullptr) const {
         const int col0 = u.pn * BM + wc * 32 + 4 * fq;
 #pragma unroll
         for (int ai = 0; ai < 2; ++ai) {
             const int row0 = u.pm * BM + ai * HALF + wr * 64 + fr;
-            f32x4 xv[4][2][2];
+            u32x2 xw[4][2][2];
 #pragma unroll
             for (int m = 0; m < 4; ++m)
 #pragma unroll
                 for (int bj = 0; bj < 2; ++bj)
 #pragma unroll
-                    for (int n = 0; n < 2; ++n) xv[m][bj][n] = __builtin_nontemporal_load((const f32x4*)(X + (size_t)(row0 + m * 16) * DM + col0 + bj * HALF + n * 16));
+                    for (int n = 0; n < 2; ++n) { if (xin) xw[m][bj][n] = (u32x2){0u, 0u}; else xw[m][bj][n] = __builtin_nontemporal_load((const u32x2*)(X + (size_t)(row0 + m * 16) * DM + col0 + bj * HALF + n * 16)); }
             asm volatile("" ::: "memory");
             float ssv[4];
 #pragma unroll
@@ -188,13 +199,14 @@
 #pragma unroll
                 for (int bj = 0; bj < 2; ++bj) { u32x4 hb;
 #pragma unroll
-                    for (int n = 0; n < 2; ++n) { const f32x4 hv = xv[m][bj][n] + acc[ai][bj][m][n]; acc[ai][bj][m][n] = hv;
+                    for (int n = 0; n < 2; ++n) { const u32x2 xq = xw[m][bj][n]; const f32x4 hv = (f32x4){bf_lo(xq.x), bf_hi(xq.x), bf_lo(xq.y), bf_hi(xq.y)} + acc[ai][bj][m][n]; acc[ai][bj][m][n] = hv;
                         hb[2 * n] = cvtpk(hv[0], hv[1]); hb[2 * n + 1] = cvtpk(hv[2], hv[3]); ss += (hv[0] * hv[0] + hv[1] * hv[1]) + (hv[2] * hv[2] + hv[3] * hv[3]); }
                     if (store) *(u32x4*)(h0_piece(u.pm, u.pn, wr, wc, fr, fq) + (((ai * 4 + m) * 2 + bj) << 9)) = hb; }
                 ss += __shfl_xor(ss, 16); ss += __shfl_xor(ss, 32); ssv[m] = ss; }
             if (fq == 0) {
 #pragma unroll
-                for (int m = 0; m < 4; ++m) __hip_atomic_store(rowss + (size_t)(row0 + m * 16) * 64 + u.pn * 4 + wc, ssv[m], __ATOMIC_RELAXED, __HIP_MEMORY_SCOPE_AGENT); }
+                for (int m = 0; m < 4; ++m) { if (red) red[((ai * HALF + wr * 64 + m * 16 + fr) << 2) + wc] = ssv[m];
+                    else __hip_atomic_store(rowss + (size_t)(row0 + m * 16) * 64 + u.pn * 4 + wc, ssv[m], __ATOMIC_RELAXED, __HIP_MEMORY_SCOPE_AGENT); } }
             asm volatile("" ::: "memory");
         }
     }
@@ -205,7 +217,13 @@
     __device__ __forceinline__ void fused(f32x4 (&acc)[2][2][4][2], const Unit& u, int wr, int wc, int fr, int fq, PG8_LAS unsigned char* lds, int wid, int lane) const {
         PG8_LAS float* S = (PG8_LAS float*)lds;
         PG8_LAS unsigned* flag = (PG8_LAS unsigned*)(lds + 2048);
-        tile_h(acc, u, wr, wc, fr, fq, false);
+        PG8_LAS float* red = xin ? (PG8_LAS float*)(lds + 4096) : nullptr;
+        tile_h(acc, u, wr, wc, fr, fq, false, red);
+        if (xin) {
+            asm volatile("s_waitcnt lgkmcnt(0)" ::: "memory"); __builtin_amdgcn_s_barrier(); asm volatile("" ::: "memory");
+            const int t2 = wid * 64 + lane;
+            if (t2 < 256) { const f32x4 q4 = *(const PG8_LAS f32x4*)(red + 4 * t2); __hip_atomic_store(rowss + (size_t)(u.pm * BM + t2) * 64 + u.pn, (q4[0] + q4[1]) + (q4[2] + q4[3]), __ATOMIC_RELAXED, __HIP_MEMORY_SCOPE_AGENT); }
+        }
         asm volatile("s_waitcnt vmcnt(0)" ::: "memory");
         __builtin_amdgcn_s_barrier(); asm volatile("" ::: "memory");
         unsigned* c = cnt + 64 * u.pm;
@@ -218,8 +236,11 @@
             if (lane == 0) { flag[0] = dead ? 1u : 0u; if (dead) __hip_atomic_store(tmo, 1u, __ATOMIC_RELAXED, __HIP_MEMORY_SCOPE_AGENT); }
         }
         asm volatile("s_waitcnt vmcnt(0) lgkmcnt(0)" ::: "memory"); __builtin_amdgcn_s_barrier(); asm volatile("" ::: "memory");
-        { const int tid = wid * 64 + lane, row = tid >> 1, hf = tid & 1; const float* rp = rowss + (size_t)(u.pm * BM + row) * 64 + 32 * hf; float s = 0.f;
-          { f32x4 v0, v1, v2, v3, v4, v5, v6, v7;
+        { const int tid = wid * 64 + lane, row = tid >> 1, hf = tid & 1; const float* rp = rowss + (size_t)(u.pm * BM + row) * 64 + (xin ? 8 : 32) * hf; float s = 0.f;
+          if (xin) { f32x4 v0, v1;
+            asm volatile("global_load_dwordx4 %0, %2, off sc1\n\tglobal_load_dwordx4 %1, %2, off offset:16 sc1\n\ts_waitcnt vmcnt(0)" : "=&v"(v0), "=&v"(v1) : "v"(rp) : "memory");
+            s += (v0[0] + v0[1]) + (v0[2] + v0[3]); s += (v1[0] + v1[1]) + (v1[2] + v1[3]); }
+          else { f32x4 v0, v1, v2, v3, v4, v5, v6, v7;
             asm volatile("global_load_dwordx4 %0, %8, off sc1\n\tglobal_load_dwordx4 %1, %8, off offset:16 sc1\n\tglobal_load_dwordx4 %2, %8, off offset:32 sc1\n\tglobal_load_dwordx4 %3, %8, off offset:48 sc1\n\t"
                          "global_load_dwordx4 %4, %8, off offset:64 sc1\n\tglobal_load_dwordx4 %5, %8, off offset:80 sc1\n\tglobal_load_dwordx4 %6, %8, off offset:96 sc1\n\tglobal_load_dwordx4 %7, %8, off offset:112 sc1\n\t"
                          "s_waitcnt vmcnt(0)" : "=&v"(v0), "=&v"(v1), "=&v"(v2), "=&v"(v3), "=&v"(v4), "=&v"(v5), "=&v"(v6), "=&v"(v7) : "v"(rp) : "memory");
@@ -273,7 +294,10 @@
         }
     }
 };
-template <class Epi, class Sched, bool ALIGN_EPI = false, bool SP2 = false, bool F8 = false, int MIXK = 0>
+template <class T, class = void> struct PreOf { struct type {}; static constexpr bool value = false; };
+template <class T> struct PreOf<T, decltype((void)T::PREFETCH)> { using type = typename T::Pre; static constexpr bool value = true; };
+template <class T> constexpr bool pre_v = PreOf<T>::value;
+template <class Epi, class Sched, bool ALIGN_EPI = false, bool SP2 = false, bool F8 = false, int MIXK = 0, int XK = 0>
 __device__ __forceinline__ void gemm_phase(PG8_LAS unsigned char* lds, const Gemm g, const Sched& S, const Epi& E, int wid) {
     const int lane = hw_lane(), tid = wid * 64 + lane, wr = wid >> 2, wc = wid & 3, fr = lane & 15, fq = lane >> 4;
     const int pitch = g.pitch, nt = g.nt;
@@ -318,6 +342,7 @@
                 for (int n = 0; n < 2; ++n) acc[a][b][m][n] = (f32x4){0.f, 0.f, 0.f, 0.f};
     bf16x8 At[4][2], B0[2][2], B1[2][2];
     const char* cA = (const char*)g.A + (size_t)cur.pm * tstep; const char* cB = (const char*)g.Bt + (size_t)cur.pn * tstep;
+    typename PreOf<Epi>::type pre; if constexpr (pre_v<Epi>) E.prefetch(pre, cur, wr, wc, fr, fq);
     S.a_ready(cur);
     if constexpr (SP2) {
         PG8_STAGE(PG8_SB(0, 0), cB, voffB); PG8_STAGE(PG8_SB(0, 1), cB + hstepB, voffB); PG8_STAGE(PG8_SA(0, 0), cA, voffA); PG8_STAGE(PG8_SA(0, 1), cA + hstep, voffA);
@@ -352,10 +377,14 @@
             PG8_LDA(At, 1, 1); PG8_STAGE(PG8_SB(1, 0), b3, voffB); PG8_STAGE(PG8_SB(1, 1), b3 + hstepB, voffB); PG8_STAGE(PG8_SA(1, 0), a3, voffA);
             PG8_WAIT_V(8); PG8_WAIT_L(0); PG8_BAR; PG8_MMA8(1, 0, At, B0); PG8_MMA8(1, 1, At, B1); PG8_BAR; PG8_SCHED;
             }
+            const int ntm = nt - XK;
+            const char* xA = XK > 0 ? (const char*)g.X + (size_t)cur.pm * tstep + (size_t)cur.pn * 512 : cA;
+#define PG8_A_AT(t) ((XK > 0 && (t) >= ntm) ? xA + (size_t)((t) - ntm) * 128 : cA + PG8_KOFS(t))
+#define PG8_B_AT(t) ((XK > 0 && (t) >= ntm) ? cB + 2048 + (size_t)((t) - ntm) * 128 : cB + PG8_KOFS(t))
             for (int t = MIXK; t < nt; t += 2) {
             const bool last = (t == nt - 2);
-            const char* a1 = cA + PG8_KOFS(t + 1);
-            const char* a2 = last ? nA : cA + PG8_KOFS(t + 2); const char* b2 = last ? nB : cB + PG8_KOFS(t + 2);
+            const char* a1 = PG8_A_AT(t + 1);
+            const char* a2 = last ? nA : PG8_A_AT(t + 2); const char* b2 = last ? nB : PG8_B_AT(t + 2);
             const char* a3 = a2 + kstep; const char* b3 = b2 + kstep;
             if (last && has_next) S.a_ready(nxt);
             PG8_LDB(B0, 0, 0); PG8_LDB(B1, 0, 1); PG8_SCHED; PG8_LDA(At, 0, 0); PG8_STAGE(PG8_SA(1, 1), a1 + hstep, voffA);
@@ -405,7 +434,8 @@
         }
         if constexpr (ALIGN_EPI) { if (wr == 0) PG8_BAR; }
         { const int le = hw_lane();
-          if constexpr (!Epi::AFTER_DRAIN) { E(acc, cur, wr, wc, le & 15, le >> 4); S.done(cur); }
+          if constexpr (pre_v<Epi>) { E(acc, pre, cur, wr, wc, le & 15, le >> 4); S.done(cur); }
+          else if constexpr (!Epi::AFTER_DRAIN) { E(acc, cur, wr, wc, le & 15, le >> 4); S.done(cur); }
           else { if (has_next) { E(acc, cur, wr, wc, le & 15, le >> 4); S.done(cur); } } }
         if (!has_next) break;
 #pragma unroll
@@ -417,6 +447,7 @@
 #pragma unroll
                     for (int n = 0; n < 2; ++n) acc[a][b][m][n] = (f32x4){0.f, 0.f, 0.f, 0.f};
         cur = nxt; cA = nA; cB = nB; ++ui;
+        if constexpr (pre_v<Epi>) { const int le = hw_lane(); E.prefetch(pre, cur, wr, wc, le & 15, le >> 4); }
         if constexpr (ALIGN_EPI) { if (wr == 1) PG8_BAR; }
     }
     PG8_WAIT_V(0);
@@ -433,6 +464,8 @@
 #undef PG8_MM
 #undef PG8_CAT
 #undef PG8_KOFS
+#undef PG8_A_AT
+#undef PG8_B_AT
 #undef PG8_WAIT_V
 #undef PG8_WAIT_L
 #undef PG8_BAR
@@ -462,7 +495,8 @@
 constexpr size_t WS_TH = 752 * MiB;
 constexpr size_t WS_BZT = 754 * MiB;
 constexpr size_t WS_KVZ8 = 760 * MiB;
-constexpr size_t WS_END = 809 * MiB;
+constexpr size_t WS_RSTD = 809 * MiB;
+constexpr size_t WS_END = 810 * MiB;
 constexpr int CW_BAR = 4096;
 constexpr int CW_ITEM = 64;
 constexpr int CW_PANEL = 8192;
@@ -478,6 +512,7 @@
 #define RLX_AGENT __ATOMIC_RELAXED, __HIP_MEMORY_SCOPE_AGENT
 #define LDS_WAIT() asm volatile("s_waitcnt lgkmcnt(0)" ::: "memory")
 #define VM_WAIT() asm volatile("s_waitcnt vmcnt(0)" ::: "memory")
+#define LDS_BARRIER() do { asm volatile("s_waitcnt lgkmcnt(0)" ::: "memory"); __builtin_amdgcn_s_barrier(); asm volatile("" ::: "memory"); } while (0)
 
 #define XB_TMO      128
 #define XB_XCNT(j)  (256  + 64 * (j))
@@ -529,10 +564,11 @@
             const unsigned tg = og / nx;
             if (og + 1u == (tg + 1u) * nx) xb_add(&bar[XB_TOPGEN], 1u);
             else XB_SPIN(xb_ld(&bar[XB_TOPGEN]) == tg, bar);
+            xb_add(&bar[XB_XGEN(b.x)], 1u);
             asm volatile("s_waitcnt vmcnt(0)" ::: "memory");
         } else {
             asm volatile("buffer_inv sc1" ::: "memory");
-            XB_SPIN(xb_ld(&bar[XB_TOPGEN]) == gen, bar);
+            XB_SPIN(xb_ld(&bar[XB_XGEN(b.x)]) == gen, bar);
             asm volatile("s_waitcnt vmcnt(0)" ::: "memory");
         }
     }
@@ -545,7 +581,7 @@
     unsigned* ctl;
     int wave, vcu, G;
     const float *x, *ng, *w_in, *conv_w, *w_out, *rel_bias, *fg; float* out;
-    bf16_t *WinT, *WoutT, *U, *PROJ, *MIX, *PART; unsigned char *W8, *U8, *KVZ8; float *TH, *BZT; float *LSE, *KSUM, *ROWSS; unsigned short* LIST; int* CNT;
+    bf16_t *WinT, *WoutT, *U, *PROJ, *MIX, *PART; unsigned char *W8, *U8, *KVZ8; float *TH, *BZT; float *LSE, *KSUM, *ROWSS, *RSTD; unsigned short* LIST; int* CNT;
 };
 
 __device__ __forceinline__ float wave_sum(float v) {
@@ -565,7 +601,7 @@
     for (int ii = 0; ii < 4; ++ii) { const int kp = 4 * wave + ii; u32x4 d;
         d.x = cvtpk(v[2 * ii][0], v[2 * ii + 1][0]); d.y = cvtpk(v[2 * ii][1], v[2 * ii + 1][1]); d.z = cvtpk(v[2 * ii][2], v[2 * ii + 1][2]); d.w = cvtpk(v[2 * ii][3], v[2 * ii + 1][3]);
         *(LAS u32x4*)(T + kp * 256 + ((4 * lane) ^ (wave << 2))) = d; }
-    LDS_WAIT(); __syncthreads();
+    LDS_BARRIER();
 #pragma unroll
     for (int i = 0; i < 4; ++i) { const int idx = tid + 512 * i, n = idx >> 3, c = idx & 7; u32x4 o;
         const LAS unsigned* tp = T + (4 * c) * 256 + (n ^ (c << 2));
@@ -574,7 +610,7 @@
         bf16_t* rowp = WT + (size_t)R * 4096;
         if (KPERM) { const int kp = 128 * (kb >> 1) + 16 * (2 * (kb & 1) + (c >> 2)) + 4 * (c & 3); *(u32x2*)(rowp + kp) = (u32x2){o.x, o.y}; *(u32x2*)(rowp + kp + 64) = (u32x2){o.z, o.w}; }
         else *(u32x4*)(rowp + 64 * kb + 8 * c) = o; }
-    LDS_WAIT(); __syncthreads();
+    LDS_BARRIER();
 }
 template <bool WOUT> __device__ __forceinline__ void p0_tile_store_f8(const f32x4 (&v)[8], unsigned char* W8, int kb, int nb8, LAS unsigned* T, int tid, int wave, int lane) {
 #pragma unroll
@@ -586,7 +622,7 @@
 #undef W8C
         }
         *(LAS u32x4*)(T + kq * 256 + ((4 * lane) ^ (((kq >> 2) & 3) << 3))) = d; }
-    LDS_WAIT(); __syncthreads();
+    LDS_BARRIER();
 #pragma unroll
     for (int i = 0; i < 2; ++i) { const int idx = tid + 512 * i, n = idx >> 2, c = idx & 3; u32x4 o;
         const LAS unsigned* tp = T + (4 * c) * 256 + (n ^ (c << 3));
@@ -597,20 +633,28 @@
         } else {
         int R = 256 * nb8 + n; if (R >= COL_ZA) R = (R & ~127) + hperm(R & 127);
         *(u32x4*)(W8 + (size_t)R * 4096 + 64 * kb + 16 * c) = o; } }
-    LDS_WAIT(); __syncthreads();
+    LDS_BARRIER();
 }
 __device__ __forceinline__ void p0_decode(int it, const float* w_in, const float* w_out, bf16_t* WinT, bf16_t* WoutT, const float*& W, int& N, bf16_t*& WT, int& kb, int& nb) {
-    if (it < 4096) { W = w_in; N = PW; WT = WinT; nb = it & 63; kb = it >> 6; }
+    if (it < 4096) { W = w_in; N = PW; WT = WinT; nb = (it < 2048 ? 0 : 32) + (it & 31); kb = (it & 2047) >> 5; }
     else { const int r = it - 4096; W = w_out; N = DM; WT = WoutT; nb = r & 15; kb = r >> 4; }
 }
 __device__ __forceinline__ void p0_tile_out(const f32x4 (&v)[8], Frame& F, bf16_t* WT, int kb, int nb, LAS unsigned* T, int tid, int lane) {
     if (WT == F.WinT && nb < 32) p0_tile_store_f8<false>(v, F.W8, kb, nb, T, tid, F.wave, lane);
     else if (WT == F.WoutT && kb < 32) p0_tile_store_f8<true>(v, (unsigned char*)F.WoutT, kb, nb, T, tid, F.wave, lane);
-    else if (WT == F.WinT) p0_tile_store<false, true>(v, WT, kb, nb, T, tid, F.wave, lane);
+    else if (WT == F.WinT) {
+        f32x4 w[8];
+#pragma unroll
+        for (int i = 0; i < 8; ++i) w[i] = v[i] * F.ng[64 * kb + 8 * F.wave + i];
+        p0_tile_store<false, true>(w, WT, kb, nb, T, tid, F.wave, lane); }
     else p0_tile_store<false, false>(v, WT, kb, nb, T, tid, F.wave, lane);
 }
 __device__ __forceinline__ void p0_prologue(Frame& F) {
     const int lane = hw_lane(), tid = F.wave * 64 + lane;
+    { const int gt = F.vcu * 512 + tid, NT = F.G * 512;
+      for (int i = gt; i < DM * 32; i += NT) { const int n = i >> 5, c = i & 31; u32x4 v = {0u, 0u, 0u, 0u};
+          if (((n & 255) >> 3) == c) v[(n & 7) >> 1] = (n & 1) ? 0x3F800000u : 0x00003F80u;
+          *(u32x4*)((unsigned char*)F.WoutT + (size_t)n * 8192 + 2048 + 16 * c) = v; } }
     { const int gt = F.vcu * 512 + tid, NT = F.G * 512; for (int i = gt; i < NB * 2048 / 4; i += NT) ((f32x4*)F.KSUM)[i] = (f32x4){0.f, 0.f, 0.f, 0.f}; }
     {
         LAS unsigned* T = (LAS unsigned*)F.lds;
@@ -631,20 +675,34 @@
     }
     {
         const int gw = F.vcu * NWAVES + F.wave, NGW = F.G * NWAVES;
-        for (int row = gw; row < SEQ; row += NGW) {
-            const f32x4* xr = (const f32x4*)(F.x + (size_t)row * DM) + lane; f32x4 v[16]; float ss = 0.f;
-#pragma unroll
-            for (int j = 0; j < 16; ++j) { v[j] = __builtin_nontemporal_load(xr + 64 * j); ss += (v[j][0] * v[j][0] + v[j][1] * v[j][1]) + (v[j][2] * v[j][2] + v[j][3] * v[j][3]); }
-            const float rstd = 1.0f / sqrtf(wave_sum(ss) * (1.f / DM) + EPS);
-            const f32x4* gr = (const f32x4*)F.ng + lane; u32x2* o8 = (u32x2*)(F.U + (size_t)row * DM) + lane; unsigned* o4 = (unsigned*)(F.U8 + (size_t)row * DM) + lane;
-#pragma unroll
-            for (int j = 0; j < 16; ++j) { const f32x4 g = gr[64 * j]; const float u0 = v[j][0] * rstd * g[0], u1 = v[j][1] * rstd * g[1], u2 = v[j][2] * rstd * g[2], u3 = v[j][3] * rstd * g[3];
-                u32x2 w; w.x = cvtpk(u0, u1); w.y = cvtpk(u2, u3); o8[64 * j] = w;
-
+        f32x4 va[16], vb[16], gg[16];
+        { const f32x4* gr0 = (const f32x4*)F.ng + lane;
+#pragma unroll
+          for (int j = 0; j < 16; ++j) gg[j] = gr0[64 * j]; }
+#define ROW_LOAD(dst, row_) do { const f32x4* xr_ = (const f32x4*)(F.x + (size_t)(row_) * DM) + lane; _Pragma("unroll") for (int j = 0; j < 16; ++j) dst[j] = __builtin_nontemporal_load(xr_ + 64 * j); } while (0)
 #define U8C(x) __builtin_amdgcn_fmed3f((x) * 4.f, -448.f, 448.f)
-                int w8 = __builtin_amdgcn_cvt_pk_fp8_f32(U8C(u0), U8C(u1), 0, false); w8 = __builtin_amdgcn_cvt_pk_fp8_f32(U8C(u2), U8C(u3), w8, true); o4[64 * j] = (unsigned)w8; }
+#define ROW_OUT(v, row_) do { float ss = 0.f; _Pragma("unroll") for (int j = 0; j < 16; ++j) ss += (v[j][0] * v[j][0] + v[j][1] * v[j][1]) + (v[j][2] * v[j][2] + v[j][3] * v[j][3]); \
+            const float rstd = 1.0f / sqrtf(wave_sum(ss) * (1.f / DM) + EPS); \
+            if (lane == 0) F.RSTD[row_] = rstd; \
+            u32x2* o8 = (u32x2*)(F.U + (size_t)(row_) * DM) + lane; unsigned* o4 = (unsigned*)(F.U8 + (size_t)(row_) * DM) + lane; \
+            _Pragma("unroll") for (int j = 0; j < 16; ++j) { const f32x4 g = gg[j]; const float u0 = v[j][0] * rstd * g[0], u1 = v[j][1] * rstd * g[1], u2 = v[j][2] * rstd * g[2], u3 = v[j][3] * rstd * g[3]; \
+                u32x2 w; w.x = cvtpk(v[j][0], v[j][1]); w.y = cvtpk(v[j][2], v[j][3]); o8[64 * j] = w;        \
+                int w8 = __builtin_amdgcn_cvt_pk_fp8_f32(U8C(u0), U8C(u1), 0, false); w8 = __builtin_amdgcn_cvt_pk_fp8_f32(U8C(u2), U8C(u3), w8, true); o4[64 * j] = (unsigned)w8; } } while (0)
+        int row = gw;
+        if (row < SEQ) ROW_LOAD(va, row);
+        while (row < SEQ) {
+            const int r2 = row + NGW;
+            if (r2 < SEQ) ROW_LOAD(vb, r2);
+            ROW_OUT(va, row);
+            row = r2; if (row >= SEQ) break;
+            const int r3 = row + NGW;
+            if (r3 < SEQ) ROW_LOAD(va, r3);
+            ROW_OUT(vb, row);
+            row = r3;
+        }
+#undef ROW_LOAD
+#undef ROW_OUT
 #undef U8C
-        }
     }
 }
 
@@ -653,43 +711,51 @@
     else if (TOP_BETTER(v, i, v1, i1)) { v2 = v1; i2 = i1; v1 = (v); i1 = (i); } else if (TOP_BETTER(v, i, v2, i2)) { v2 = (v); i2 = (i); } } while (0)
 __device__ __forceinline__ void p2_route(Frame& F) {
     const int lane = hw_lane(), tid = F.wave * 64 + lane;
-    LAS int* lcnt = (LAS int*)F.lds;
+    const int grp = F.wave >> 2, w4 = F.wave & 3, tl = tid & 255;
+    LAS int* lcnt = (LAS int*)F.lds + 32 * grp;
     const int r32 = lane & 31, hi = lane >> 5;
-    for (int u = F.vcu; u < NH * (NB - 1); u += F.G) {
-        const int h = u & 15, qb = 1 + (u >> 4);
-        if (tid < 32) lcnt[tid] = 0;
+    for (int pr = F.vcu; 2 * pr < NH * (NB - 1); pr += F.G) {
+        const int u = 2 * pr + grp; const bool act = u < NH * (NB - 1);
+        const int h = u & 15, qb = act ? 1 + (u >> 4) : 1;
+        if (tl < 32) lcnt[tl] = 0;
         __syncthreads();
-        bf16x8 khi[8], klo[8], q[8];
-        const float* kp = F.KSUM + (size_t)r32 * 2048 + h * HD + 8 * hi;
-        const int ql = 32 * F.wave + r32, s = qb * BLK + ql;
-        const bf16_t* qp = F.PROJ + ((size_t)h * HSQ + s) * HD + 8 * hi;
-#pragma unroll
-        for (int st = 0; st < 8; ++st) {
-            const f32x4 a = *(const f32x4*)(kp + 16 * st), b = *(const f32x4*)(kp + 16 * st + 4);
-            float f[8] = {a[0], a[1], a[2], a[3], b[0], b[1], b[2], b[3]}; u32x4 wh, wl; unsigned hh[4], ll[4];
-#pragma unroll
-            for (int e = 0; e < 4; ++e) { const float x0 = f[2 * e] * (1.f / 256.f), x1 = f[2 * e + 1] * (1.f / 256.f); const unsigned w = cvtpk(x0, x1); hh[e] = w; ll[e] = cvtpk(x0 - bf_lo(w), x1 - bf_hi(w)); }
-            wh = (u32x4){hh[0], hh[1], hh[2], hh[3]}; wl = (u32x4){ll[0], ll[1], ll[2], ll[3]};
-            khi[st] = __builtin_bit_cast(bf16x8, wh); klo[st] = __builtin_bit_cast(bf16x8, wl);
-            q[st] = *(const bf16x8*)(qp + 16 * st);
-        }
-        f32x16 acc; for (int r = 0; r < 16; ++r) acc[r] = 0.f;
-#pragma unroll
-        for (int st = 0; st < 8; ++st) { acc = __builtin_amdgcn_mfma_f32_32x32x16_bf16(khi[st], q[st], acc, 0, 0, 0); acc = __builtin_amdgcn_mfma_f32_32x32x16_bf16(klo[st], q[st], acc, 0, 0, 0); }
-        float v0 = -INFINITY, v1 = -INFINITY, v2 = -INFINITY; int i0 = 64, i1 = 65, i2 = 66;
-#pragma unroll
-        for (int r = 0; r < 16; ++r) { const int blk = crow(r, hi); const float v = (blk < qb) ? acc[r] : -INFINITY; TOP_INSERT(v, blk); }
-        { const float p0 = __shfl_xor(v0, 32), p1 = __shfl_xor(v1, 32), p2 = __shfl_xor(v2, 32); const int j0 = __shfl_xor(i0, 32), j1 = __shfl_xor(i1, 32), j2 = __shfl_xor(i2, 32);
-          TOP_INSERT(p0, j0); TOP_INSERT(p1, j1); TOP_INSERT(p2, j2); }
-        const int nv = qb < 3 ? qb : 3;
-        if (hi == 0) {
-            const int sel[3] = {i0, i1, i2};
-#pragma unroll
-            for (int r = 0; r < 3; ++r) if (r < nv) { const int n = sel[r]; const int pos = __hip_atomic_fetch_add(lcnt + n, 1, __ATOMIC_RELAXED, __HIP_MEMORY_SCOPE_WORKGROUP);
-                F.LIST[(((size_t)h * NB + n) * NB + qb) * BLK + pos] = (unsigned short)(s | (r << 13)); }
+        if (act) {
+            bf16x8 khi[8], klo[8];
+            const float* kp = F.KSUM + (size_t)r32 * 2048 + h * HD + 8 * hi;
+#pragma unroll
+            for (int st = 0; st < 8; ++st) {
+                const f32x4 a = *(const f32x4*)(kp + 16 * st), b = *(const f32x4*)(kp + 16 * st + 4);
+                float f[8] = {a[0], a[1], a[2], a[3], b[0], b[1], b[2], b[3]}; u32x4 wh, wl; unsigned hh[4], ll[4];
+#pragma unroll
+                for (int e = 0; e < 4; ++e) { const float x0 = f[2 * e] * (1.f / 256.f), x1 = f[2 * e + 1] * (1.f / 256.f); const unsigned w = cvtpk(x0, x1); hh[e] = w; ll[e] = cvtpk(x0 - bf_lo(w), x1 - bf_hi(w)); }
+                wh = (u32x4){hh[0], hh[1], hh[2], hh[3]}; wl = (u32x4){ll[0], ll[1], ll[2], ll[3]};
+                khi[st] = __builtin_bit_cast(bf16x8, wh); klo[st] = __builtin_bit_cast(bf16x8, wl);
+            }
+            for (int half = 0; half < 2; ++half) {
+                const int ql = 32 * (w4 + 4 * half) + r32, s = qb * BLK + ql;
+                const bf16_t* qp = F.PROJ + ((size_t)h * HSQ + s) * HD + 8 * hi;
+                bf16x8 q[8];
+#pragma unroll
+                for (int st = 0; st < 8; ++st) q[st] = *(const bf16x8*)(qp + 16 * st);
+                f32x16 acc; for (int r = 0; r < 16; ++r) acc[r] = 0.f;
+#pragma unroll
+                for (int st = 0; st < 8; ++st) { acc = __builtin_amdgcn_mfma_f32_32x32x16_bf16(khi[st], q[st], acc, 0, 0, 0); acc = __builtin_amdgcn_mfma_f32_32x32x16_bf16(klo[st], q[st], acc, 0, 0, 0); }
+                float v0 = -INFINITY, v1 = -INFINITY, v2 = -INFINITY; int i0 = 64, i1 = 65, i2 = 66;
+#pragma unroll
+                for (int r = 0; r < 16; ++r) { const int blk = crow(r, hi); const float v = (blk < qb) ? acc[r] : -INFINITY; TOP_INSERT(v, blk); }
+                { const float p0 = __shfl_xor(v0, 32), p1 = __shfl_xor(v1, 32), p2 = __shfl_xor(v2, 32); const int j0 = __shfl_xor(i0, 32), j1 = __shfl_xor(i1, 32), j2 = __shfl_xor(i2, 32);
+                  TOP_INSERT(p0, j0); TOP_INSERT(p1, j1); TOP_INSERT(p2, j2); }
+                const int nv = qb < 3 ? qb : 3;
+                if (hi == 0) {
+                    const int sel[3] = {i0, i1, i2};
+#pragma unroll
+                    for (int r = 0; r < 3; ++r) if (r < nv) { const int n = sel[r]; const int pos = __hip_atomic_fetch_add(lcnt + n, 1, __ATOMIC_RELAXED, __HIP_MEMORY_SCOPE_WORKGROUP);
+                        F.LIST[(((size_t)h * NB + n) * NB + qb) * BLK + pos] = (unsigned short)(s | (r << 13)); }
+                }
+            }
         }
         LDS_WAIT(); __syncthreads();
-        if (tid < qb) F.CNT[((size_t)h * NB + tid) * NB + qb] = lcnt[tid];
+        if (act && tl < qb) F.CNT[((size_t)h * NB + tl) * NB + qb] = lcnt[tl];
         __syncthreads();
     }
 }
@@ -873,8 +939,12 @@
         if (cva > cvb) {
             LAS unsigned* T = (LAS unsigned*)F.lds;
             const int lane2 = hw_lane(), tid2 = F.wave * 64 + lane2;
-            for (int q = 0; q < 4; ++q) { const int r = 4 * cvb + q, nb = r & 15, kb = r >> 4; f32x4 v[8];
-                p0_tile_load(v, F.w_out, DM, kb, nb, F.wave, lane2); p0_tile_out(v, F, F.WoutT, kb, nb, T, tid2, lane2); }
+            f32x4 va[8], vb[8]; const int r0 = 4 * cvb;
+            p0_tile_load(va, F.w_out, DM, (r0 + 0) >> 4, (r0 + 0) & 15, F.wave, lane2);
+            p0_tile_load(vb, F.w_out, DM, (r0 + 1) >> 4, (r0 + 1) & 15, F.wave, lane2); p0_tile_out(va, F, F.WoutT, (r0 + 0) >> 4, (r0 + 0) & 15, T, tid2, lane2);
+            p0_tile_load(va, F.w_out, DM, (r0 + 2) >> 4, (r0 + 2) & 15, F.wave, lane2); p0_tile_out(vb, F, F.WoutT, (r0 + 1) >> 4, (r0 + 1) & 15, T, tid2, lane2);
+            p0_tile_load(vb, F.w_out, DM, (r0 + 3) >> 4, (r0 + 3) & 15, F.wave, lane2); p0_tile_out(va, F, F.WoutT, (r0 + 2) >> 4, (r0 + 2) & 15, T, tid2, lane2);
+            p0_tile_out(vb, F, F.WoutT, (r0 + 3) >> 4, (r0 + 3) & 15, T, tid2, lane2);
             continue;
         }
         const int item = qi - cvb;
@@ -904,11 +974,10 @@
 }
 
 __device__ __forceinline__ void p3b_own_combine(Frame& F) {
-    const int lane = hw_lane(), tid = F.wave * 64 + lane;
     LAS unsigned char* Kl = F.lds; LAS unsigned char* Vl = F.lds + 65536;
     LAS float* lut = (LAS float*)(F.lds + ATT_LUT_OFF);
-    const int r32 = lane & 31, hi = lane >> 5;
     for (int p = F.vcu; p < NH * NB; p += F.G) {
+        const int lane = hw_lane(), r32 = lane & 31, hi = lane >> 5;
         const int h = p & 15, qb = p >> 4;
         att_stage_kv(F, h, qb, Kl, Vl, lut);
         LDS_WAIT(); __syncthreads();
@@ -932,25 +1001,26 @@
         const float iw = 1.0f / wsum; wo = wo * iw / (l * 8.f);
 #pragma unroll
         for (int r = 0; r < 3; ++r) w[r] *= iw * (1.f / 16.f);
-        const unsigned char* pp = (const unsigned char*)F.PART + (((size_t)h * HSQ + s) * 4) * HD + 16 * hi;
-        const unsigned char* zp = F.KVZ8 + ((size_t)(2 * NH + h) * HSQ + s) * HD + 16 * hi;
+        const int lane3 = hw_lane(), hi3 = lane3 >> 5, s3 = qb * BLK + 32 * F.wave + (lane3 & 31);
+        const unsigned char* pp = (const unsigned char*)F.PART + (((size_t)h * HSQ + s3) * 4) * HD + 16 * hi3;
+        const unsigned char* zp = F.KVZ8 + ((size_t)(2 * NH + h) * HSQ + s3) * HD + 16 * hi3;
 #pragma unroll
         for (int d0 = 0; d0 < 4; ++d0) for (int e = 0; e < 16; ++e) o[d0][e] *= wo;
-#pragma unroll
-        for (int r = 0; r < 3; ++r) if (r < nv) {
-            u32x4 pv[4];
-#pragma unroll
-            for (int d0 = 0; d0 < 4; ++d0) pv[d0] = *(const u32x4*)(pp + r * HD + 32 * d0);
-#pragma unroll
-            for (int d0 = 0; d0 < 4; ++d0)
-#pragma unroll
-                for (int q4 = 0; q4 < 4; ++q4) { const int x = (int)pv[d0][q4]; const f32x2_t lo = __builtin_amdgcn_cvt_pk_f32_fp8(x, false), hi2 = __builtin_amdgcn_cvt_pk_f32_fp8(x, true);
-                    o[d0][4 * q4 + 0] += w[r] * lo[0]; o[d0][4 * q4 + 1] += w[r] * lo[1]; o[d0][4 * q4 + 2] += w[r] * hi2[0]; o[d0][4 * q4 + 3] += w[r] * hi2[1]; }
-        }
+        u32x4 pa[4], pb[4], zv[4];
+#define P3B_LD(dst, r) do { _Pragma("unroll") for (int d0 = 0; d0 < 4; ++d0) dst[d0] = *(const u32x4*)(pp + (r) * HD + 32 * d0); } while (0)
+#define P3B_USE(srcv, r) do { _Pragma("unroll") for (int d0 = 0; d0 < 4; ++d0) _Pragma("unroll") for (int q4 = 0; q4 < 4; ++q4) { const int x = (int)srcv[d0][q4]; \
+            const f32x2_t lo = __builtin_amdgcn_cvt_pk_f32_fp8(x, false), hi2 = __builtin_amdgcn_cvt_pk_f32_fp8(x, true); \
+            o[d0][4 * q4 + 0] += w[r] * lo[0]; o[d0][4 * q4 + 1] += w[r] * lo[1]; o[d0][4 * q4 + 2] += w[r] * hi2[0]; o[d0][4 * q4 + 3] += w[r] * hi2[1]; } } while (0)
+#define P3B_LDZ() do { _Pragma("unroll") for (int d0 = 0; d0 < 4; ++d0) zv[d0] = *(const u32x4*)(zp + 32 * d0); } while (0)
+        asm volatile("" ::: "memory");
+        if (nv == 3) { P3B_LD(pa, 0); P3B_LD(pb, 1); asm volatile("" ::: "memory"); P3B_USE(pa, 0); P3B_LD(pa, 2); asm volatile("" ::: "memory"); P3B_USE(pb, 1); P3B_LDZ(); asm volatile("" ::: "memory"); P3B_USE(pa, 2); }
+        else if (nv == 2) { P3B_LD(pa, 0); P3B_LD(pb, 1); asm volatile("" ::: "memory"); P3B_USE(pa, 0); P3B_LDZ(); asm volatile("" ::: "memory"); P3B_USE(pb, 1); }
+        else if (nv == 1) { P3B_LD(pa, 0); P3B_LDZ(); asm volatile("" ::: "memory"); P3B_USE(pa, 0); }
+        else { P3B_LDZ(); }
+#undef P3B_LD
+#undef P3B_USE
+#undef P3B_LDZ
         {
-            u32x4 zv[4];
-#pragma unroll
-            for (int d0 = 0; d0 < 4; ++d0) zv[d0] = *(const u32x4*)(zp + 32 * d0);
             unsigned char* mp8 = (unsigned char*)F.MIX + (size_t)s * (2 * DM) + h * HD + 16 * hi;
 #define MIX8(v, zz) __builtin_amdgcn_fmed3f((v) * silu_f((zz) * 0.125f) * 16.f, -448.f, 448.f)
 #pragma unroll
@@ -1013,7 +1083,7 @@
     F.x = args.x; F.ng = args.ng; F.w_in = args.w_in; F.conv_w = args.conv_w; F.w_out = args.w_out; F.rel_bias = args.rel_bias; F.fg = args.fg; F.out = args.out;
     F.WinT = (bf16_t*)(ws + WS_WIN); F.WoutT = (bf16_t*)(ws + WS_WOUT); F.U = (bf16_t*)(ws + WS_U); F.PROJ = (bf16_t*)(ws + WS_PROJ); F.MIX = (bf16_t*)(ws + WS_MIX); F.PART = (bf16_t*)(ws + WS_PART);
     F.W8 = ws + WS_W8; F.U8 = ws + WS_U8; F.KVZ8 = ws + WS_KVZ8; F.TH = (float*)(ws + WS_TH); F.BZT = (float*)(ws + WS_BZT);
-    F.LSE = (float*)(ws + WS_LSE); F.KSUM = (float*)(ws + WS_KSUM); F.ROWSS = (float*)(ws + WS_ROWSS); F.LIST = (unsigned short*)(ws + WS_LIST); F.CNT = (int*)(ws + WS_CNT);
+    F.LSE = (float*)(ws + WS_LSE); F.KSUM = (float*)(ws + WS_KSUM); F.ROWSS = (float*)(ws + WS_ROWSS); F.RSTD = (float*)(ws + WS_RSTD); F.LIST = (unsigned short*)(ws + WS_LIST); F.CNT = (int*)(ws + WS_CNT);
     for (int u = threadIdx.x; u < (LDS_BYTES - LDSCTL_OFF) / 4; u += NWAVES * 64) ((LAS unsigned*)(F.lds + LDSCTL_OFF))[u] = 0u;
     __syncthreads();
     XcdBarrier bar; bar.bar = F.ctl + CW_BAR; bar.x = 0; bar.st = nullptr;
@@ -1025,14 +1095,14 @@
     if (IN(0)) { p0_prologue(F); if (BOTH(0)) GRID_BAR(); }
     if (IN(1)) {
         {
+            pg8::Gemm g{F.U, F.WinT + (size_t)8192 * DM, SEQ, 8192, 8192, 64}; pg8::StaticOrder S; S.init(SEQ, 8192, F.G, (int)blockIdx.x);
+            pg8::EpiConv E{F.MIX, F.conv_w, F.TH, F.BZT, F.RSTD};
+            pg8::gemm_phase<pg8::EpiConv, pg8::StaticOrder, true, true, false>(F.lds, g, S, E, F.wave);
+        }
+        {
             pg8::Gemm g{F.U8, F.W8, SEQ, 8192, 4096, 32}; pg8::StaticOrder S; S.init(SEQ, 8192, F.G, (int)blockIdx.x);
             pg8::EpiProj E{F.PROJ, AW, F.KSUM, F.KVZ8};
             pg8::gemm_phase<pg8::EpiProj, pg8::StaticOrder, true, true, true>(F.lds, g, S, E, F.wave);
-        }
-        {
-            pg8::Gemm g{F.U, F.WinT + (size_t)8192 * DM, SEQ, 8192, 8192, 64}; pg8::StaticOrder S; S.init(SEQ, 8192, F.G, (int)blockIdx.x);
-            pg8::EpiConv E{F.MIX, F.conv_w, F.TH, F.BZT};
-            pg8::gemm_phase<pg8::EpiConv, pg8::StaticOrder, true, true, false>(F.lds, g, S, E, F.wave);
         }
         if (BOTH(1)) GRID_BAR();
     }
@@ -1040,23 +1110,24 @@
     if (IN(3)) { p3a_selected(F, CW_ITEM); if (BOTH(3)) GRID_BAR(); }
     if (IN(4)) { p3b_own_combine(F); p4_mix(F); if (BOTH(4)) GRID_BAR(); }
     if (IN(5)) {
-        pg8::Gemm g{F.MIX, F.WoutT, SEQ, DM, 8192, 48};
+        pg8::Gemm g{F.MIX, F.WoutT, SEQ, DM, 8192, 52, F.U};
+        pg8::Gemm g48{F.MIX, F.WoutT, SEQ, DM, 8192, 48};
         pg8::StaticOrder S; S.init(SEQ, DM, F.G, (int)blockIdx.x);
         pg8::Unit u0, u1; const bool two = S.next(0, u0) && S.next(1, u1) && !S.next(2, u1) && S.next(1, u1) && u0.pm == u1.pm;
         if (F.G == 256) {
             const int c = (int)blockIdx.x, xcd = c & 7, off = c >> 3;
             for (int r = 0; r < 2; ++r) {
                 pg8::OneUnit S1; S1.u.pm = 8 * (xcd >> 1) + 4 * r + (off & 3); S1.u.pn = 8 * (xcd & 1) + (off >> 2);
-                pg8::EpiOutNorm E{F.x, F.out, F.ROWSS, F.fg, F.ctl + CW_PANEL, F.ctl + CW_TMO, -1, F.PART, 16u};
-                pg8::gemm_phase<pg8::EpiOutNorm, pg8::OneUnit, true, true, false, 16>(F.lds, g, S1, E, F.wave);
+                pg8::EpiOutNorm E{F.U, F.out, F.ROWSS, F.fg, F.ctl + CW_PANEL, F.ctl + CW_TMO, -1, F.PART, 16u, true};
+                pg8::gemm_phase<pg8::EpiOutNorm, pg8::OneUnit, true, true, false, 16, 4>(F.lds, g, S1, E, F.wave);
                 __syncthreads();
             }
         } else if (two) {
-            pg8::EpiOutNorm E{F.x, F.out, F.ROWSS, F.fg, F.ctl + CW_PANEL, F.ctl + CW_TMO, u0.pn, F.PART, 8u};
-            pg8::gemm_phase<pg8::EpiOutNorm, pg8::StaticOrder, true, true, false, 16>(F.lds, g, S, E, F.wave);
+            pg8::EpiOutNorm E{F.U, F.out, F.ROWSS, F.fg, F.ctl + CW_PANEL, F.ctl + CW_TMO, u0.pn, F.PART, 8u, false};
+            pg8::gemm_phase<pg8::EpiOutNorm, pg8::StaticOrder, true, true, false, 16>(F.lds, g48, S, E, F.wave);
         } else {
             pg8::EpiOut E{F.x, F.out, F.ROWSS};
-            pg8::gemm_phase<pg8::EpiOut, pg8::StaticOrder, true, true, false, 16>(F.lds, g, S, E, F.wave);
+            pg8::gemm_phase<pg8::EpiOut, pg8::StaticOrder, true, true, false, 16>(F.lds, g48, S, E, F.wave);
             GRID_BAR(); p6_final(F);
         }
     }
```

New measurement: 1.001 ms. 1.03x faster.
